# Kernel optimization log

Measured on AMD Instinct MI355X. Metric: run time of the kernel, lower is better.

Reference implementation:

```python
"""Hybrid bidirectional encoder trunk (4 interleaved layers) applied to two request groups with shared weights.

Layer i uses token mixer (i mod 3): 0 = chunked gMLP spatial gating, 1 = differential attention with partial rotary,
2 = grouped 2-D Fourier mixing. Every layer: macaron half-step SwiGLU -> token mixer -> memory cross-attention ->
macaron half-step SwiGLU, each sub-layer wrapped in sandwich RMSNorm (pre-norm on input, post-norm on output before
the residual add).

Inputs : x_prompt (BATCH, SEQ, D_MODEL), x_sample (DEC_BATCH, DEC_SEQ, D_MODEL),
         mem_prompt (BATCH, 256, D_MODEL), mem_sample (DEC_BATCH, 256, D_MODEL), then weights.
Outputs: (y_prompt (BATCH, SEQ, D_MODEL), y_sample (DEC_BATCH, DEC_SEQ, D_MODEL)).
"""
import math
import jax, jax.numpy as jnp
from jax import lax

D_MODEL = 2048
BATCH = 1
SEQ = 8192
DEPTH = 4
DEC_BATCH = 8
DEC_SEQ = 4096

N_MIXERS = 3
N_A_LAYERS = (DEPTH + 2) // 3
N_B_LAYERS = (DEPTH + 1) // 3
N_C_LAYERS = DEPTH // 3
N_MEM = 256
D_FF = 5504
CHUNK = 128
A_WIDTH = D_MODEL
A_GROUPS = 8
A_GROUP_DIM = A_WIDTH // A_GROUPS
B_HEADS = 8
B_HEAD_DIM = D_MODEL // (2 * B_HEADS)
B_VALUE_DIM = 2 * B_HEAD_DIM
ROT_DIM = B_HEAD_DIM // 4
ROPE_THETA = 500000.0
Q_BLOCK = 128
C_GROUPS = 8
C_GROUP_DIM = D_MODEL // C_GROUPS
X_HEADS = 4
X_HEAD_DIM = 128
X_WIDTH = X_HEADS * X_HEAD_DIM
NORM_EPS = 1e-6
SUBLN_EPS = 1e-5
LN_EPS = 1e-5


F32 = jnp.float32


def rmsnorm(x, g, eps=NORM_EPS):
    xf = x.astype(F32)
    y = xf * lax.rsqrt(jnp.mean(xf * xf, axis=-1, keepdims=True) + eps)
    return (y * g.astype(F32)).astype(x.dtype)


def layernorm(x, g, b, eps=LN_EPS):
    xf = x.astype(F32)
    mu = jnp.mean(xf, axis=-1, keepdims=True)
    xc = xf - mu
    var = jnp.mean(xc * xc, axis=-1, keepdims=True)
    return (xc * lax.rsqrt(var + eps) * g.astype(F32) + b.astype(F32)).astype(x.dtype)


def swiglu(x, w_gate, w_up, w_down):
    return (jax.nn.silu(x @ w_gate) * (x @ w_up)) @ w_down


def chunked_gmlp(xn, w_in, ln_g, ln_b, w_s, b_s, w_out):
    b, s, _ = xn.shape
    h = jax.nn.gelu(xn @ w_in, approximate=False)
    u, v = jnp.split(h, 2, axis=-1)
    v = layernorm(v, ln_g, ln_b)
    v = v.reshape(b, s // CHUNK, CHUNK, A_GROUPS, A_GROUP_DIM)
    mixed = jnp.einsum('gpq,bcqgd->bcpgd', w_s, v) + b_s.T[:, :, None]
    return (u * mixed.reshape(b, s, A_WIDTH)) @ w_out


def rotary_tables(s):
    inv_freq = 1.0 / (ROPE_THETA ** (jnp.arange(0, ROT_DIM, 2, dtype=F32) / ROT_DIM))
    ang = jnp.arange(s, dtype=F32)[:, None] * inv_freq[None, :]
    return jnp.cos(ang), jnp.sin(ang)


def partial_rotary(x, cos, sin):
    xf = x.astype(F32)
    half = ROT_DIM // 2
    x1 = xf[..., :half]
    x2 = xf[..., half:ROT_DIM]
    c = cos[None, :, None, None, :]
    sn = sin[None, :, None, None, :]
    out = jnp.concatenate([x1 * c - x2 * sn, x2 * c + x1 * sn, xf[..., ROT_DIM:]], axis=-1)
    return out.astype(x.dtype)


def diff_attention(xn, w_qkv, lam_q1, lam_k1, lam_q2, lam_k2, subln_g, w_out, layer_idx):
    b, s, _ = xn.shape
    q, k, v = jnp.split(xn @ w_qkv, 3, axis=-1)
    q = q.reshape(b, s, B_HEADS, 2, B_HEAD_DIM)
    k = k.reshape(b, s, B_HEADS, 2, B_HEAD_DIM)
    v = v.reshape(b, s, B_HEADS, B_VALUE_DIM)
    cos, sin = rotary_tables(s)
    q = partial_rotary(q, cos, sin) * (B_HEAD_DIM ** -0.5)
    k = partial_rotary(k, cos, sin)
    lam_init = 0.8 - 0.6 * math.exp(-0.3 * layer_idx)
    lam = (jnp.exp(jnp.sum(lam_q1.astype(F32) * lam_k1.astype(F32)))
           - jnp.exp(jnp.sum(lam_q2.astype(F32) * lam_k2.astype(F32))) + lam_init)
    q_blocks = jnp.moveaxis(q.reshape(b, s // Q_BLOCK, Q_BLOCK, B_HEADS, 2, B_HEAD_DIM), 1, 0)

    def attend(qb):
        scores = jnp.einsum('bqhcd,bkhcd->bhcqk', qb, k, preferred_element_type=F32)
        p = jax.nn.softmax(scores, axis=-1)
        diff = (p[:, :, 0] - lam * p[:, :, 1]).astype(v.dtype)
        return jnp.einsum('bhqk,bkhe->bqhe', diff, v)

    o = lax.map(attend, q_blocks)
    o = jnp.moveaxis(o, 0, 1).reshape(b, s, B_HEADS, B_VALUE_DIM)
    o = rmsnorm(o, subln_g, eps=SUBLN_EPS) * (1.0 - lam_init)
    return o.reshape(b, s, D_MODEL) @ w_out


def fourier_mix(xn, w_out):
    b, s, _ = xn.shape
    g = xn.reshape(b, s, C_GROUPS, C_GROUP_DIM).astype(F32)
    mixed = jnp.fft.fft2(g, axes=(1, 3), norm="ortho").real
    return mixed.reshape(b, s, D_MODEL).astype(xn.dtype) @ w_out


def memory_cross_attention(xn, mem_n, w_q, w_kv, w_out):
    b, s, _ = xn.shape
    m = mem_n.shape[1]
    q = (xn @ w_q).reshape(b, s, X_HEADS, X_HEAD_DIM) * (X_HEAD_DIM ** -0.5)
    k, v = jnp.split(mem_n @ w_kv, 2, axis=-1)
    k = k.reshape(b, m, X_HEADS, X_HEAD_DIM)
    v = v.reshape(b, m, X_HEADS, X_HEAD_DIM)
    scores = jnp.einsum('bqhd,bmhd->bhqm', q, k, preferred_element_type=F32)
    p = jax.nn.softmax(scores, axis=-1).astype(v.dtype)
    o = jnp.einsum('bhqm,bmhd->bqhd', p, v).reshape(b, s, X_WIDTH)
    return o @ w_out


def encoder_trunk(x, mem, p):
    for i in range(DEPTH):
        kind, slot = i % N_MIXERS, i // N_MIXERS
        h = rmsnorm(x, p["ln_pre"][i, 0])
        f = swiglu(h, p["ffn_w_gate"][i, 0], p["ffn_w_up"][i, 0], p["ffn_w_down"][i, 0])
        x = x + 0.5 * rmsnorm(f, p["ln_post"][i, 0])
        h = rmsnorm(x, p["ln_pre"][i, 1])
        if kind == 0:
            m = chunked_gmlp(h, p["a_w_in"][slot], p["a_ln_g"][slot], p["a_ln_b"][slot],
                             p["a_w_s"][slot], p["a_b_s"][slot], p["a_w_out"][slot])
        elif kind == 1:
            m = diff_attention(h, p["b_w_qkv"][slot], p["b_lam_q1"][slot], p["b_lam_k1"][slot],
                               p["b_lam_q2"][slot], p["b_lam_k2"][slot], p["b_subln"][slot],
                               p["b_w_out"][slot], i)
        else:
            m = fourier_mix(h, p["c_w_out"][slot])
        x = x + rmsnorm(m, p["ln_post"][i, 1])
        h = rmsnorm(x, p["ln_pre"][i, 2])
        mem_n = rmsnorm(mem, p["ln_mem"][i])
        c = memory_cross_attention(h, mem_n, p["x_w_q"][i], p["x_w_kv"][i], p["x_w_out"][i])
        x = x + rmsnorm(c, p["ln_post"][i, 2])
        h = rmsnorm(x, p["ln_pre"][i, 3])
        f = swiglu(h, p["ffn_w_gate"][i, 1], p["ffn_w_up"][i, 1], p["ffn_w_down"][i, 1])
        x = x + 0.5 * rmsnorm(f, p["ln_post"][i, 3])
    return x


def _normal(key, shape, scale):
    return jax.random.normal(key, shape, F32) * scale


def setup_inputs(seed: int = 0) -> dict:
    key = jax.random.key(seed)
    ks = jax.random.split(key, 27)
    D = D_MODEL
    return {
        "x_prompt": _normal(ks[0], (BATCH, SEQ, D), 1.0),
        "x_sample": _normal(ks[1], (DEC_BATCH, DEC_SEQ, D), 1.0),
        "mem_prompt": _normal(ks[2], (BATCH, N_MEM, D), 1.0),
        "mem_sample": _normal(ks[3], (DEC_BATCH, N_MEM, D), 1.0),
        "ln_pre": 1.0 + _normal(ks[4], (DEPTH, 4, D), 0.02),
        "ln_post": 1.0 + _normal(ks[5], (DEPTH, 4, D), 0.02),
        "ln_mem": 1.0 + _normal(ks[6], (DEPTH, D), 0.02),
        "ffn_w_gate": _normal(ks[7], (DEPTH, 2, D, D_FF), D ** -0.5),
        "ffn_w_up": _normal(ks[8], (DEPTH, 2, D, D_FF), D ** -0.5),
        "ffn_w_down": _normal(ks[9], (DEPTH, 2, D_FF, D), D_FF ** -0.5),
        "a_w_in": _normal(ks[10], (N_A_LAYERS, D, 2 * A_WIDTH), D ** -0.5),
        "a_ln_g": 1.0 + _normal(ks[11], (N_A_LAYERS, A_WIDTH), 0.02),
        "a_ln_b": _normal(ks[12], (N_A_LAYERS, A_WIDTH), 0.02),
        "a_w_s": _normal(ks[13], (N_A_LAYERS, A_GROUPS, CHUNK, CHUNK), CHUNK ** -0.5),
        "a_b_s": 1.0 + _normal(ks[14], (N_A_LAYERS, A_GROUPS, CHUNK), 0.02),
        "a_w_out": _normal(ks[15], (N_A_LAYERS, A_WIDTH, D), A_WIDTH ** -0.5),
        "b_w_qkv": _normal(ks[16], (N_B_LAYERS, D, 3 * D), D ** -0.5),
        "b_lam_q1": _normal(ks[17], (N_B_LAYERS, B_HEAD_DIM), 0.1),
        "b_lam_k1": _normal(ks[18], (N_B_LAYERS, B_HEAD_DIM), 0.1),
        "b_lam_q2": _normal(ks[19], (N_B_LAYERS, B_HEAD_DIM), 0.1),
        "b_lam_k2": _normal(ks[20], (N_B_LAYERS, B_HEAD_DIM), 0.1),
        "b_subln": 1.0 + _normal(ks[21], (N_B_LAYERS, B_VALUE_DIM), 0.02),
        "b_w_out": _normal(ks[22], (N_B_LAYERS, D, D), D ** -0.5),
        "c_w_out": _normal(ks[23], (N_C_LAYERS, D, D), D ** -0.5),
        "x_w_q": _normal(ks[24], (DEPTH, D, X_WIDTH), D ** -0.5),
        "x_w_kv": _normal(ks[25], (DEPTH, D, 2 * X_WIDTH), D ** -0.5),
        "x_w_out": _normal(ks[26], (DEPTH, X_WIDTH, D), X_WIDTH ** -0.5),
    }


def reference(x_prompt, x_sample, mem_prompt, mem_sample, ln_pre, ln_post, ln_mem,
              ffn_w_gate, ffn_w_up, ffn_w_down, a_w_in, a_ln_g, a_ln_b, a_w_s, a_b_s, a_w_out,
              b_w_qkv, b_lam_q1, b_lam_k1, b_lam_q2, b_lam_k2, b_subln, b_w_out, c_w_out,
              x_w_q, x_w_kv, x_w_out):
    params = {
        "ln_pre": ln_pre, "ln_post": ln_post, "ln_mem": ln_mem,
        "ffn_w_gate": ffn_w_gate, "ffn_w_up": ffn_w_up, "ffn_w_down": ffn_w_down,
        "a_w_in": a_w_in, "a_ln_g": a_ln_g, "a_ln_b": a_ln_b, "a_w_s": a_w_s, "a_b_s": a_b_s,
        "a_w_out": a_w_out,
        "b_w_qkv": b_w_qkv, "b_lam_q1": b_lam_q1, "b_lam_k1": b_lam_k1, "b_lam_q2": b_lam_q2,
        "b_lam_k2": b_lam_k2, "b_subln": b_subln, "b_w_out": b_w_out,
        "c_w_out": c_w_out,
        "x_w_q": x_w_q, "x_w_kv": x_w_kv, "x_w_out": x_w_out,
    }
    y_prompt = encoder_trunk(x_prompt, mem_prompt, params)
    y_sample = encoder_trunk(x_sample, mem_sample, params)
    return (y_prompt, y_sample)
```

## Files before the change

kernel.hip:

```cpp
#include <hip/hip_runtime.h>
#include <cstdio>
#include <cstdint>

#ifndef MK_PER_PHASE
#define MK_PER_PHASE 0
#endif

#define LAS __attribute__((address_space(3)))
#define GAS __attribute__((address_space(1)))
typedef unsigned short bf16_t;
typedef short bf16x8 __attribute__((ext_vector_type(8)));
typedef short s16x4 __attribute__((ext_vector_type(4)));
typedef float f32x2 __attribute__((ext_vector_type(2)));
typedef float f32x4 __attribute__((ext_vector_type(4)));
typedef float f32x16 __attribute__((ext_vector_type(16)));
typedef unsigned u32x2 __attribute__((ext_vector_type(2)));
typedef unsigned u32x4 __attribute__((ext_vector_type(4)));

constexpr int D = 2048, NTOK = 40960, NPROMPT = 8192, SSAMP = 4096, DFF = 5504, NMEMTOK = 2304, NLAYER = 4;
constexpr int NWAVES = 8, NTHREADS = 512;

constexpr size_t MiB = 1u << 20;
constexpr size_t WS_CTL = 0, CTL_ZERO_BYTES = 1 * MiB;
constexpr size_t WS_ROPE_COS = 1 * MiB, WS_ROPE_SIN = WS_ROPE_COS + 512 * 1024;
constexpr size_t WS_CS = 2 * MiB;
constexpr size_t WS_WSP = 2 * MiB + 512 * 1024;
constexpr size_t WS_STATS = 3 * MiB;
constexpr size_t WS_KV = 4 * MiB;
constexpr size_t WS_MEMN = 22 * MiB;
constexpr size_t WS_AWIN = 58 * MiB;
constexpr size_t WS_AWOUT = 90 * MiB;
constexpr size_t WS_BWQKV = 106 * MiB;
constexpr size_t WS_BWOUT = 130 * MiB;
constexpr size_t WS_CWOUT = 138 * MiB;
constexpr size_t WS_XWQ = 146 * MiB;
constexpr size_t WS_XWKV = 154 * MiB;
constexpr size_t WS_XWOUT = 170 * MiB;
constexpr size_t WS_W1 = 178 * MiB;
constexpr size_t WS_WD = 221 * MiB;
constexpr size_t WS_H = 244 * MiB;
constexpr size_t WS_A = 404 * MiB;
constexpr size_t WS_B = 884 * MiB;
constexpr size_t WS_END = 1204 * MiB;
constexpr int CW_BAR = 4096;

constexpr int RING_BYTES = 131072;
constexpr int MISC_OFF = RING_BYTES + 320;
constexpr int LDS_BYTES = 147456;

__device__ __forceinline__ unsigned f2bf(float f) { unsigned u = __builtin_bit_cast(unsigned, f); return (u + 0x7fffu + ((u >> 16) & 1u)) >> 16; }
__device__ __forceinline__ unsigned cvt_pk_bf16(float lo, float hi) { unsigned r; asm volatile("v_cvt_pk_bf16_f32 %0, %1, %2" : "=v"(r) : "v"(lo), "v"(hi)); return r; }
__device__ __forceinline__ float bf_lo(unsigned w) { return __builtin_bit_cast(float, w << 16); }
__device__ __forceinline__ float bf_hi(unsigned w) { return __builtin_bit_cast(float, w & 0xffff0000u); }
__device__ __forceinline__ float wave_sum(float v, int lane) {
#pragma unroll
    for (int o = 1; o < 64; o <<= 1) v += __builtin_bit_cast(float, __builtin_amdgcn_ds_bpermute((lane ^ o) << 2, __builtin_bit_cast(int, v)));
    return v;
}
__device__ __forceinline__ int lane_id_asm() { int l; asm volatile("v_mbcnt_lo_u32_b32 %0, -1, 0\n\tv_mbcnt_hi_u32_b32 %0, -1, %0" : "=v"(l)); return l; }
#define LDS_WAIT() asm volatile("s_waitcnt lgkmcnt(0)" ::: "memory")
#define VM_WAIT() asm volatile("s_waitcnt vmcnt(0)" ::: "memory")

namespace pg8 {
constexpr int BM = 256, BK = 64, HALF = 128, HTB = HALF * BK * 2, STAGE_BYTES = 8 * HTB, NXCD = 8, WGM = 8;
__host__ __device__ __forceinline__ int lds_byte(int r, int c) { const int st = (r >> 4) * 2 + (c >> 5), rr = r & 15, cc = c & 31, ob = rr * 64 + cc * 2; return st * 1024 + (ob ^ (((ob >> 9) & 1) << 5)); }
__host__ __device__ __forceinline__ void stage_rc(int b, int& R, int& C) { const int st = b / 1024, sb = b % 1024, swz = sb ^ (((sb >> 9) & 1) << 5); R = (st >> 1) * 16 + swz / 64; C = (st & 1) * 32 + (swz % 64) / 2; }
__host__ __device__ __forceinline__ int perm32(int rho) { const int n = rho >> 4, i = rho & 15; return 8 * (i >> 2) + 4 * n + (i & 3); }

struct Unit { int pm, pn, z, ldc; size_t offA, offB, offC; };

struct StdOrder {
    int nM, nN, nwg, G, c, ldc; size_t sA, sB, sCm, sCn;
    __device__ void init(int M, int N, int lda, int ldb, int ldc_, int G_, int c_, int cn = 256) { nM = M / BM; nN = N / BM; nwg = nM * nN; G = G_; c = c_; ldc = ldc_; sA = (size_t)BM * lda; sB = (size_t)BM * ldb; sCm = (size_t)BM * ldc_; sCn = (size_t)cn; }
    __device__ __forceinline__ bool next(int i, Unit& u) const {
        const long L = (long)i * G + c; if (L >= nwg) return false;
        int wgid = (int)L; { const int q = nwg / NXCD, r = nwg % NXCD, xcd = wgid % NXCD, off = wgid / NXCD; wgid = (xcd < r ? xcd * (q + 1) : r * (q + 1) + (xcd - r) * q) + off; }
        const int nig = WGM * nN, gid = wgid / nig, fm = gid * WGM, gsz = (nM - fm) < WGM ? (nM - fm) : WGM;
        u.pm = fm + ((wgid % nig) % gsz); u.pn = (wgid % nig) / gsz; u.z = 0; u.ldc = ldc;
        u.offA = (size_t)u.pm * sA; u.offB = (size_t)u.pn * sB; u.offC = (size_t)u.pm * sCm + (size_t)u.pn * sCn; return true;
    }
};
struct BatchOrder {
    int nM, nN, nZ, G, c, ldc; size_t sAm, sAz, sBn, sBz, sCm, sCn, sCz;
    __device__ __forceinline__ bool next(int i, Unit& u) const {
        const long L = (long)i * G + c; const int per = nM * nN; if (L >= (long)per * nZ) return false;
        const int z = (int)(L / per), r = (int)(L % per); u.z = z; u.pm = r % nM; u.pn = r / nM; u.ldc = ldc;
        u.offA = (size_t)u.pm * sAm + (size_t)z * sAz; u.offB = (size_t)u.pn * sBn + (size_t)z * sBz; u.offC = (size_t)u.pm * sCm + (size_t)u.pn * sCn + (size_t)z * sCz; return true;
    }
};
struct F1Order {
    int G, c;
    __device__ __forceinline__ bool next(int i, Unit& u) const {
        const long L = (long)i * G + c; if (L >= 2560) return false;
        const int g = (int)(L / 320), r = (int)(L % 320); u.z = g; u.pm = r & 1; u.pn = r >> 1;
        u.offA = (size_t)u.pm * 256 * 256; u.offB = (size_t)u.pn * 256 * 2048 + (size_t)g * 256;
        if (u.pn < 32) { u.ldc = 16384; u.offC = (size_t)(g * 256) * 16384 + (size_t)u.pm * 8192 + (size_t)u.pn * 256; }
        else { const int rr = u.pn - 32, bb = rr >> 4, s0 = (rr & 15) * 256; u.ldc = 8192; u.offC = (size_t)2048 * 16384 + (size_t)bb * 2048 * 8192 + (size_t)(g * 256) * 8192 + (size_t)u.pm * 4096 + s0; }
        return true;
    }
};

__device__ __forceinline__ f32x2 gelu_pk(f32x2 v) {
    const f32x2 av = __builtin_elementwise_abs(v), d = av * 0.2316418882f + 1.0f;
    f32x2 t; t.x = __builtin_amdgcn_rcpf(d.x); t.y = __builtin_amdgcn_rcpf(d.y);
    f32x2 q = t * 0.5307027145f + (-0.7265760135f); q = q * t + 0.7107068705f; q = q * t + (-0.142248368f); q = q * t + 0.127414796f; q = q * t;
    const f32x2 s = (v * v) * (-0.72134752044f);
    f32x2 e; e.x = __builtin_amdgcn_exp2f(s.x); e.y = __builtin_amdgcn_exp2f(s.y);
    const f32x2 m = v * (q * e), r = v - m;
    f32x2 o; o.x = v.x < 0.f ? m.x : r.x; o.y = v.y < 0.f ? m.y : r.y; return o;
}
template <int ACT  > struct EpiBf16 {
    bf16_t* O; float scale;
    __device__ __forceinline__ void operator()(const f32x4 (&acc)[2][2][4][2], const Unit& u, int wr, int wc, int fr, int fq) const {
        bf16_t* base = O + u.offC + (size_t)(wr * 64 + fr) * u.ldc + wc * 32 + 8 * fq;
#pragma unroll
        for (int ai = 0; ai < 2; ++ai)
#pragma unroll
            for (int m = 0; m < 4; ++m) { bf16_t* rowp = base + (size_t)(ai * HALF + m * 16) * u.ldc;
#pragma unroll
                for (int bj = 0; bj < 2; ++bj) { f32x4 v0 = acc[ai][bj][m][0], v1 = acc[ai][bj][m][1];
                    if (ACT == 1) { f32x2 a = gelu_pk((f32x2){v0[0], v0[1]}), b = gelu_pk((f32x2){v0[2], v0[3]}), c = gelu_pk((f32x2){v1[0], v1[1]}), d = gelu_pk((f32x2){v1[2], v1[3]});
                        v0 = (f32x4){a.x, a.y, b.x, b.y}; v1 = (f32x4){c.x, c.y, d.x, d.y}; }
                    v0 = v0 * scale; v1 = v1 * scale; u32x4 w; w.x = cvt_pk_bf16(v0[0], v0[1]); w.y = cvt_pk_bf16(v0[2], v0[3]); w.z = cvt_pk_bf16(v1[0], v1[1]); w.w = cvt_pk_bf16(v1[2], v1[3]);
                    *(u32x4*)(rowp + bj * HALF) = w; } }
    }
};
struct EpiSwiGLU {
    bf16_t* O;
    __device__ __forceinline__ void operator()(const f32x4 (&acc)[2][2][4][2], const Unit& u, int wr, int wc, int fr, int fq) const {
        bf16_t* base = O + (size_t)(u.pm * BM + wr * 64 + fr) * DFF + u.pn * 128 + wc * 32 + 8 * fq;
#pragma unroll
        for (int ai = 0; ai < 2; ++ai)
#pragma unroll
            for (int m = 0; m < 4; ++m) { bf16_t* rowp = base + (size_t)(ai * HALF + m * 16) * DFF; float r[8];
#pragma unroll
                for (int n = 0; n < 2; ++n)
#pragma unroll
                    for (int j = 0; j < 4; ++j) { const float g = acc[ai][0][m][n][j], up = acc[ai][1][m][n][j];
                        const float sg = g * __builtin_amdgcn_rcpf(1.0f + __builtin_amdgcn_exp2f(-1.4426950408889634f * g)); r[n * 4 + j] = sg * up; }
                u32x4 w; w.x = cvt_pk_bf16(r[0], r[1]); w.y = cvt_pk_bf16(r[2], r[3]); w.z = cvt_pk_bf16(r[4], r[5]); w.w = cvt_pk_bf16(r[6], r[7]);
                *(u32x4*)rowp = w; }
    }
};
struct EpiQKV {
    bf16_t* O; const float* cosT; const float* sinT;
    __device__ __forceinline__ void operator()(const f32x4 (&acc)[2][2][4][2], const Unit& u, int wr, int wc, int fr, int fq) const {
        const int row0 = u.pm * BM + wr * 64 + fr;
        bf16_t* base = O + (size_t)row0 * 6144 + u.pn * BM + wc * 32 + 8 * fq;
        const bool rot = (u.pn < 16) && (wc == 0);
        const float sgn = (fq < 2) ? -1.0f : 1.0f;
#pragma unroll
        for (int ai = 0; ai < 2; ++ai)
#pragma unroll
            for (int m = 0; m < 4; ++m) { const int row = row0 + ai * HALF + m * 16; bf16_t* rowp = base + (size_t)(ai * HALF + m * 16) * 6144;
                f32x4 cs[2], sn[2];
                if (rot) { const int pos = row < NPROMPT ? row : (row & (SSAMP - 1)); const int to = pos * 16 + 8 * (fq & 1);
                    cs[0] = *(const f32x4*)(cosT + to); cs[1] = *(const f32x4*)(cosT + to + 4); sn[0] = *(const f32x4*)(sinT + to); sn[1] = *(const f32x4*)(sinT + to + 4); }
#pragma unroll
                for (int bj = 0; bj < 2; ++bj) { f32x4 v0 = acc[ai][bj][m][0], v1 = acc[ai][bj][m][1];
                    if (rot) {
#pragma unroll
                        for (int j = 0; j < 4; ++j) { const unsigned b0 = __builtin_bit_cast(unsigned, v0[j]), b1 = __builtin_bit_cast(unsigned, v1[j]);
                            const auto r0 = __builtin_amdgcn_permlane32_swap(b0, b0, false, false); const auto r1 = __builtin_amdgcn_permlane32_swap(b1, b1, false, false);
                            const float p0 = __builtin_bit_cast(float, fq < 2 ? r0[1] : r0[0]), p1 = __builtin_bit_cast(float, fq < 2 ? r1[1] : r1[0]);
                            v0[j] = v0[j] * cs[0][j] + sgn * p0 * sn[0][j]; v1[j] = v1[j] * cs[1][j] + sgn * p1 * sn[1][j]; } }
                    u32x4 w; w.x = cvt_pk_bf16(v0[0], v0[1]); w.y = cvt_pk_bf16(v0[2], v0[3]); w.z = cvt_pk_bf16(v1[0], v1[1]); w.w = cvt_pk_bf16(v1[2], v1[3]);
                    *(u32x4*)(rowp + bj * HALF) = w; } }
    }
};

template <class Epi, class Sched>
__device__ __forceinline__ void gemm_phase(const int tid, LAS unsigned char* lds, const bf16_t* Abase, const bf16_t* Bbase, const int lda, const int ldb, const int nt, const Sched& S, const Epi& E) {
    const int wid = __builtin_amdgcn_readfirstlane(tid >> 6), lane = tid & 63, wr = wid >> 2, wc = wid & 3, fr = lane & 15, fq = lane >> 4;
    unsigned voffA[2], voffB[2];
#pragma unroll
    for (int i = 0; i < 2; ++i) { int R, C; stage_rc(tid * 16 + i * 8192, R, C); const int Rb = (R & ~31) + perm32(R & 31);
        voffA[i] = (unsigned)(R * lda + C) * 2u; voffB[i] = (unsigned)(Rb * ldb + C) * 2u; }
    const size_t kstep = (size_t)(BK * 2);
    const size_t hstepA = (size_t)HALF * lda * 2, hstepB = (size_t)HALF * ldb * 2;
    const unsigned ldsw = (unsigned)wid * 1024u;
    const int aoff = lds_byte(wr * 64 + fr, fq * 8), boff = lds_byte(wc * 32 + fr, fq * 8);
#define PG8_SA(b, h) (((b) * 2 + (h)) * HTB)
#define PG8_SB(b, h) ((4 + (b) * 2 + (h)) * HTB)
#define PG8_STAGE(bufoff, gbase, voff) do { _Pragma("unroll") for (int _i = 0; _i < 2; ++_i) \
        __builtin_amdgcn_global_load_lds((const unsigned*)((const char*)(gbase) + (voff)[_i]), (LAS unsigned*)(lds + (bufoff) + ldsw + _i * 8192), 16, 0, 0); } while (0)
#define PG8_LDA(dst, b, h) do { _Pragma("unroll") for (int m = 0; m < 4; ++m) _Pragma("unroll") for (int k = 0; k < 2; ++k) dst[m][k] = *(const LAS bf16x8*)(lds + PG8_SA(b, h) + aoff + m * 2048 + k * 1024); } while (0)
#define PG8_LDB(dst, b, h) do { _Pragma("unroll") for (int n = 0; n < 2; ++n) _Pragma("unroll") for (int k = 0; k < 2; ++k) dst[n][k] = *(const LAS bf16x8*)(lds + PG8_SB(b, h) + boff + n * 2048 + k * 1024); } while (0)
#define PG8_MMA(ai, bj, At, Bt) do { __builtin_amdgcn_s_setprio(1); _Pragma("unroll") for (int m = 0; m < 4; ++m) _Pragma("unroll") for (int n = 0; n < 2; ++n) _Pragma("unroll") for (int k = 0; k < 2; ++k) \
        acc[ai][bj][m][n] = __builtin_amdgcn_mfma_f32_16x16x32_bf16(Bt[n][k], At[m][k], acc[ai][bj][m][n], 0, 0, 0); __builtin_amdgcn_s_setprio(0); } while (0)
#define PG8_WAIT_V(n) asm volatile("s_waitcnt vmcnt(" #n ")" ::: "memory")
#define PG8_WAIT_L(n) asm volatile("s_waitcnt lgkmcnt(" #n ")" ::: "memory")
#define PG8_BAR __builtin_amdgcn_s_barrier()
#define PG8_SCHED __builtin_amdgcn_sched_barrier(0)
    Unit cur, nxt; int ui = 0;
    if (!S.next(0, cur)) return;
    f32x4 acc[2][2][4][2];
#pragma unroll
    for (int a = 0; a < 2; ++a)
#pragma unroll
        for (int b = 0; b < 2; ++b)
#pragma unroll
            for (int m = 0; m < 4; ++m)
#pragma unroll
                for (int n = 0; n < 2; ++n) acc[a][b][m][n] = (f32x4){0.f, 0.f, 0.f, 0.f};
    bf16x8 At[4][2], B0[2][2], B1[2][2];
    const char* cA = (const char*)(Abase + cur.offA); const char* cB = (const char*)(Bbase + cur.offB);
    PG8_STAGE(PG8_SB(0, 0), cB, voffB); PG8_STAGE(PG8_SB(0, 1), cB + hstepB, voffB); PG8_STAGE(PG8_SA(0, 0), cA, voffA); PG8_STAGE(PG8_SA(0, 1), cA + hstepA, voffA);
    if (wr == 1) PG8_BAR;
    PG8_WAIT_V(2); PG8_BAR;
    PG8_STAGE(PG8_SB(1, 0), cB + kstep, voffB); PG8_STAGE(PG8_SA(1, 0), cA + kstep, voffA); PG8_STAGE(PG8_SB(1, 1), cB + hstepB + kstep, voffB);
    PG8_WAIT_V(6); PG8_BAR;
    for (;;) {
        const bool has_next = S.next(ui + 1, nxt);
        const char* nA = has_next ? (const char*)(Abase + nxt.offA) : cA; const char* nB = has_next ? (const char*)(Bbase + nxt.offB) : cB;
        for (int t = 0; t < nt; t += 2) {
            const bool last = (t == nt - 2);
            const char* a1 = cA + (size_t)(t + 1) * kstep;
            const char* a2 = last ? nA : cA + (size_t)(t + 2) * kstep; const char* b2 = last ? nB : cB + (size_t)(t + 2) * kstep;
            const char* a3 = a2 + kstep; const char* b3 = b2 + kstep;
            PG8_LDB(B0, 0, 0); PG8_LDB(B1, 0, 1); PG8_SCHED; PG8_LDA(At, 0, 0); PG8_STAGE(PG8_SA(1, 1), a1 + hstepA, voffA);
            PG8_WAIT_V(8); PG8_WAIT_L(0); PG8_BAR; PG8_MMA(0, 0, At, B0); PG8_MMA(0, 1, At, B1); PG8_BAR; PG8_SCHED;
            PG8_LDA(At, 0, 1); PG8_STAGE(PG8_SB(0, 0), b2, voffB); PG8_STAGE(PG8_SB(0, 1), b2 + hstepB, voffB); PG8_STAGE(PG8_SA(0, 0), a2, voffA);
            PG8_WAIT_V(8); PG8_WAIT_L(0); PG8_BAR; PG8_MMA(1, 0, At, B0); PG8_MMA(1, 1, At, B1); PG8_BAR; PG8_SCHED;
            PG8_LDB(B0, 1, 0); PG8_LDB(B1, 1, 1); PG8_SCHED; PG8_LDA(At, 1, 0); PG8_STAGE(PG8_SA(0, 1), a2 + hstepA, voffA);
            PG8_WAIT_V(8); PG8_WAIT_L(0); PG8_BAR; PG8_MMA(0, 0, At, B0); PG8_MMA(0, 1, At, B1); PG8_BAR; PG8_SCHED;
            PG8_LDA(At, 1, 1); PG8_STAGE(PG8_SB(1, 0), b3, voffB); PG8_STAGE(PG8_SB(1, 1), b3 + hstepB, voffB); PG8_STAGE(PG8_SA(1, 0), a3, voffA);
            PG8_WAIT_V(8); PG8_WAIT_L(0); PG8_BAR; PG8_MMA(1, 0, At, B0); PG8_MMA(1, 1, At, B1); PG8_BAR; PG8_SCHED;
        }
        if (wr == 0) PG8_BAR;
        { const int ln2 = lane_id_asm(); E(acc, cur, wr, wc, ln2 & 15, ln2 >> 4); }
        if (!has_next) break;
#pragma unroll
        for (int a = 0; a < 2; ++a)
#pragma unroll
            for (int b = 0; b < 2; ++b)
#pragma unroll
                for (int m = 0; m < 4; ++m)
#pragma unroll
                    for (int n = 0; n < 2; ++n) acc[a][b][m][n] = (f32x4){0.f, 0.f, 0.f, 0.f};
        cur = nxt; cA = nA; cB = nB; ++ui;
        if (wr == 1) PG8_BAR;
    }
    PG8_WAIT_V(0);
    PG8_BAR;
#undef PG8_SA
#undef PG8_SB
#undef PG8_STAGE
#undef PG8_LDA
#undef PG8_LDB
#undef PG8_MMA
#undef PG8_WAIT_V
#undef PG8_WAIT_L
#undef PG8_BAR
#undef PG8_SCHED
}
}

namespace att {
constexpr int AD = 128, NW = 8, QBLK = 32, KVBLK = 64;
constexpr float SCALE = 0.088388347648318440f;
constexpr float THR = 8.f;
constexpr size_t SHM_V = KVBLK * AD * 2, SHM_K = KVBLK * AD * 2, SHM_ATTN = 2 * SHM_V + 2 * SHM_K + NW * 64 * 4;
#define KSWZ(row, colB) ((row) * 256 + ((colB) ^ (((row) & 7) << 4)))
#define SBAR() __builtin_amdgcn_sched_barrier(0)
__device__ __forceinline__ int crow(int r, int hi) { return (r & 3) + 8 * (r >> 2) + 4 * hi; }
__device__ __forceinline__ unsigned cvtpk(float lo, float hi) { unsigned r; asm volatile("v_cvt_pk_bf16_f32 %0, %1, %2" : "=v"(r) : "v"(lo), "v"(hi)); return r; }
__device__ __forceinline__ void partialSM(f32x16& p0, f32x16& p1, float& m_reg, float& mn, float& alpha) {
  constexpr float C = SCALE * 1.4426950408889634f;
  float pmax = p0[0]; for (int r = 1; r < 16; ++r) pmax = fmaxf(pmax, p0[r]); for (int r = 0; r < 16; ++r) pmax = fmaxf(pmax, p1[r]);
  { auto rr = __builtin_amdgcn_permlane32_swap(__float_as_uint(pmax), __float_as_uint(pmax), false, false);
    pmax = fmaxf(__uint_as_float(rr[0]), __uint_as_float(rr[1])); }
  if (__builtin_expect(__all(pmax - m_reg <= THR / SCALE), 1)) { mn = m_reg; alpha = 1.f; }
  else { mn = fmaxf(m_reg, pmax); alpha = __builtin_amdgcn_exp2f((m_reg - mn) * C); m_reg = mn; }
  float mnC = -mn * C;
  for (int r = 0; r < 16; ++r) p0[r] = fmaf(p0[r], C, mnC); for (int r = 0; r < 16; ++r) p1[r] = fmaf(p1[r], C, mnC);
  for (int r = 0; r < 16; ++r) p0[r] = __builtin_amdgcn_exp2f(p0[r]);
}
__device__ __forceinline__ void finishSM(f32x16& p0, f32x16& p1, float alpha, float& l_reg, bf16x8& pa0, bf16x8& pa1, bf16x8& pa2, bf16x8& pa3) {
  for (int r = 0; r < 16; ++r) p1[r] = __builtin_amdgcn_exp2f(p1[r]);
  float ps = 0; for (int r = 0; r < 16; ++r) ps += p0[r]; for (int r = 0; r < 16; ++r) ps += p1[r];
  { auto rr = __builtin_amdgcn_permlane32_swap(__float_as_uint(ps), __float_as_uint(ps), false, false);
    ps = __uint_as_float(rr[0]) + __uint_as_float(rr[1]); }
  l_reg = l_reg * alpha + ps;
#define PK4(P, BASE, OUT) do { unsigned a0 = cvtpk(P[BASE + 0], P[BASE + 1]), a1 = cvtpk(P[BASE + 2], P[BASE + 3]);   \
    unsigned b0 = cvtpk(P[BASE + 4], P[BASE + 5]), b1 = cvtpk(P[BASE + 6], P[BASE + 7]);                              \
    auto r0 = __builtin_amdgcn_permlane32_swap(a0, b0, false, false); auto r1 = __builtin_amdgcn_permlane32_swap(a1, b1, false, false); \
    u32x4 w = {r0[0], r1[0], r0[1], r1[1]}; OUT = *reinterpret_cast<bf16x8*>(&w); } while (0)
  PK4(p0, 0, pa0); PK4(p0, 8, pa1); PK4(p1, 0, pa2); PK4(p1, 8, pa3);
#undef PK4
}
__device__ __forceinline__ void qkt(f32x16& p0, f32x16& p1, const bf16_t* Ks, const bf16x8* qr, int r32, int hi) {
  p0 = f32x16{}; p1 = f32x16{};
  for (int d0 = 0; d0 < 8; ++d0) { int cb = (d0 * 16 + hi * 8) * 2;
    bf16x8 b0 = *reinterpret_cast<const bf16x8*>((const char*)Ks + KSWZ(r32, cb));
    bf16x8 b1 = *reinterpret_cast<const bf16x8*>((const char*)Ks + KSWZ(32 + r32, cb));
    p0 = __builtin_amdgcn_mfma_f32_32x32x16_bf16(b0, qr[d0], p0, 0, 0, 0);
    p1 = __builtin_amdgcn_mfma_f32_32x32x16_bf16(b1, qr[d0], p1, 0, 0, 0); }
}
__device__ __forceinline__ int v_st(int k, int c) { const int kk = (k & ~0xC) | ((k & 4) << 1) | ((k & 8) >> 1); return ((kk >> 3) * 4 + (c >> 5)) * 512 + ((kk & 7) * 32 + (c & 31)) * 2; }
__device__ __forceinline__ int v_rd_base(int lane) { return ((lane & 3) << 3) | (((lane >> 2) & 3) << 6) | (((lane >> 4) & 1) << 5) | (((lane >> 5) & 1) << 8); }
constexpr int v_rd_off(int d0, int ks, int half) { return d0 * 512 + ks * 4096 + half * 2048; }
template <int OFF> __device__ __forceinline__ s16x4 tr_read(int vb) {
  s16x4 r; asm volatile("ds_read_b64_tr_b16 %0, %1 offset:%2" : "=&v"(r) : "v"(vb), "i"(OFF) : "memory"); return r;
}
template <int D0> __device__ __forceinline__ void pv_one(f32x16& od, int vb, bf16x8 pa0, bf16x8 pa1, bf16x8 pa2, bf16x8 pa3) {
  const s16x4 l0 = tr_read<v_rd_off(D0, 0, 0)>(vb), h0 = tr_read<v_rd_off(D0, 0, 1)>(vb), l1 = tr_read<v_rd_off(D0, 1, 0)>(vb), h1 = tr_read<v_rd_off(D0, 1, 1)>(vb);
  const s16x4 l2 = tr_read<v_rd_off(D0, 2, 0)>(vb), h2 = tr_read<v_rd_off(D0, 2, 1)>(vb), l3 = tr_read<v_rd_off(D0, 3, 0)>(vb), h3 = tr_read<v_rd_off(D0, 3, 1)>(vb);
  asm volatile("s_waitcnt lgkmcnt(0)" ::: "memory"); SBAR();
#define PK(L, H) (bf16x8){L[0], L[1], L[2], L[3], H[0], H[1], H[2], H[3]}
  od = __builtin_amdgcn_mfma_f32_32x32x16_bf16(pa0, PK(l0, h0), od, 0, 0, 0);
  od = __builtin_amdgcn_mfma_f32_32x32x16_bf16(pa1, PK(l1, h1), od, 0, 0, 0);
  od = __builtin_amdgcn_mfma_f32_32x32x16_bf16(pa2, PK(l2, h2), od, 0, 0, 0);
  od = __builtin_amdgcn_mfma_f32_32x32x16_bf16(pa3, PK(l3, h3), od, 0, 0, 0);
#undef PK
}
__device__ __forceinline__ void pv_d0(f32x16* o, int vb, bf16x8 pa0, bf16x8 pa1, bf16x8 pa2, bf16x8 pa3) {
  pv_one<0>(o[0], vb, pa0, pa1, pa2, pa3); pv_one<1>(o[1], vb, pa0, pa1, pa2, pa3); pv_one<2>(o[2], vb, pa0, pa1, pa2, pa3); pv_one<3>(o[3], vb, pa0, pa1, pa2, pa3);
}
template <int LDQ, int LDK, int LDO>
__device__ __forceinline__ void attn_dense_body(const int tid, const bf16_t* __restrict__ Qb, const bf16_t* __restrict__ Kh, const bf16_t* __restrict__ Vh, bf16_t* __restrict__ Ob, int seq, char* lds) {
  constexpr int SDEPTH = 2;
  const int wid = tid >> 6, lane = tid & 63, r32 = lane & 31, hi = lane >> 5;
  bf16_t* V_lds = (bf16_t*)lds; bf16_t* K_lds = (bf16_t*)(lds + 2 * SHM_V);
  float* ws = (float*)(lds + 2 * SHM_V + 2 * SHM_K) + wid * 64; float* li_l = ws; float* al_l = ws + 32;
  float m_reg = -1e30f, l_reg = 0; f32x16 o[4] = {}; bf16x8 qr[8];
  const bf16_t* Qw = Qb + (long)(wid * QBLK + r32) * LDQ + hi * 8;
#pragma unroll
  for (int d0 = 0; d0 < 8; ++d0) qr[d0] = *reinterpret_cast<const bf16x8*>(Qw + d0 * 16);
  const int sr = tid >> 4, sc = (tid & 15) * 8, vst0 = v_st(sr, sc), vst1 = v_st(32 + sr, sc);
  const int vb0 = (int)(uintptr_t)V_lds + v_rd_base(lane);
  struct { bf16x8 vs0, vs1, ks0, ks1; } sr_[SDEPTH];
#define LD8(p) (*reinterpret_cast<const bf16x8*>(p))
#define SLOAD(i, k0) do { sr_[i].vs0 = LD8(&Vh[(long)((k0) + sr) * LDK + sc]); sr_[i].vs1 = LD8(&Vh[(long)((k0) + 32 + sr) * LDK + sc]); \
    sr_[i].ks0 = LD8(&Kh[(long)((k0) + sr) * LDK + sc]); sr_[i].ks1 = LD8(&Kh[(long)((k0) + 32 + sr) * LDK + sc]); } while (0)
#define SWRITE(b, i) do { *(bf16x8*)((char*)V_lds + (b) * SHM_V + vst0) = sr_[i].vs0;          \
    *(bf16x8*)((char*)V_lds + (b) * SHM_V + vst1) = sr_[i].vs1; int kc = sc * 2;               \
    *(bf16x8*)((char*)K_lds + (b) * SHM_K + KSWZ(sr, kc)) = sr_[i].ks0;                       \
    *(bf16x8*)((char*)K_lds + (b) * SHM_K + KSWZ(32 + sr, kc)) = sr_[i].ks1; } while (0)
#define SWAIT() do { asm volatile("s_waitcnt vmcnt(4)" ::: "memory"); } while (0)
#define RESC(a) do { if (__any((a) < 1.f)) { if (hi == 0) al_l[r32] = (a); asm volatile("s_waitcnt lgkmcnt(0)" ::: "memory"); \
    for (int d = 0; d < 4; ++d) for (int r = 0; r < 16; ++r) o[d][r] *= al_l[crow(r, hi)]; } } while (0)
  f32x16 pA0, pA1, pB0, pB1; float mnA, mnB, alA, alB; bf16x8 pa0, pa1, pa2, pa3; const int NT = seq / KVBLK;
  constexpr int SE = 0, SO = SDEPTH - 1;
  SLOAD(SE, 0); asm volatile("s_waitcnt vmcnt(0)" ::: "memory"); SWRITE(0, SE); __syncthreads();
  qkt(pA0, pA1, K_lds, qr, r32, hi); partialSM(pA0, pA1, m_reg, mnA, alA);
  SLOAD(SO, KVBLK); if (2 < NT) SLOAD(SE, 2 * KVBLK);
  SWAIT(); SWRITE(1, SO); __syncthreads();
  for (int j = 1; j + 1 < NT; j += 2) {
    SBAR(); qkt(pB0, pB1, (bf16_t*)((char*)K_lds + SHM_K), qr, r32, hi);
    finishSM(pA0, pA1, alA, l_reg, pa0, pa1, pa2, pa3); SBAR();
    SLOAD(SO, (j + SDEPTH) * KVBLK); SBAR();
    pv_d0(o, vb0, pa0, pa1, pa2, pa3); partialSM(pB0, pB1, m_reg, mnB, alB);
    __syncthreads(); SWAIT(); SWRITE(0, SE);
    RESC(alB); __syncthreads();
    SBAR(); qkt(pA0, pA1, K_lds, qr, r32, hi);
    finishSM(pB0, pB1, alB, l_reg, pa0, pa1, pa2, pa3); SBAR();
    if (j + 3 < NT) SLOAD(SE, (j + 1 + SDEPTH) * KVBLK); SBAR();
    pv_d0(o, vb0 + (int)SHM_V, pa0, pa1, pa2, pa3); partialSM(pA0, pA1, m_reg, mnA, alA);
    __syncthreads(); SWAIT(); SWRITE(1, SO);
    RESC(alA); __syncthreads();
  }
  SBAR(); qkt(pB0, pB1, (bf16_t*)((char*)K_lds + SHM_K), qr, r32, hi);
  finishSM(pA0, pA1, alA, l_reg, pa0, pa1, pa2, pa3); SBAR();
  pv_d0(o, vb0, pa0, pa1, pa2, pa3); partialSM(pB0, pB1, m_reg, mnB, alB);
  __syncthreads(); RESC(alB);
  finishSM(pB0, pB1, alB, l_reg, pa0, pa1, pa2, pa3); SBAR();
  pv_d0(o, vb0 + (int)SHM_V, pa0, pa1, pa2, pa3);
  if (hi == 0) li_l[r32] = l_reg; asm volatile("s_waitcnt lgkmcnt(0)" ::: "memory");
  float rli[16];
#pragma unroll
  for (int r = 0; r < 16; ++r) rli[r] = __builtin_amdgcn_rcpf(li_l[crow(r, hi)]);
  bf16_t* Ow = Ob + (long)(wid * QBLK) * LDO;
#pragma unroll
  for (int r = 0; r < 16; ++r) { int orow = crow(r, hi);
    for (int d0 = 0; d0 < 4; ++d0) Ow[(long)orow * LDO + d0 * 32 + r32] = (bf16_t)f2bf(o[d0][r] * rli[r]); }
#undef LD8
#undef SLOAD
#undef SWRITE
#undef SWAIT
#undef RESC
}
}

#define XB_TMO      128
#define XB_XCNT(j)  (256  + 64 * (j))
#define XB_XSUB(j)  (1280 + 64 * (j))
#define XB_XGEN(j)  (2304 + 64 * (j))
#define XB_TOP      3328
#define XB_TOPGEN   3392
#define XCD_BAR_WORDS 3456
#define XB_SPIN_CAP (1u << 18)
__device__ __forceinline__ unsigned xb_ld(unsigned* p)              { return __hip_atomic_load(p, __ATOMIC_RELAXED, __HIP_MEMORY_SCOPE_AGENT); }
__device__ __forceinline__ unsigned xb_add(unsigned* p, unsigned v) { return __hip_atomic_fetch_add(p, v, __ATOMIC_RELAXED, __HIP_MEMORY_SCOPE_AGENT); }
__device__ __forceinline__ unsigned xb_xcc_id() { return (unsigned)__builtin_amdgcn_s_getreg((3 << 11) | 20) & 0xFu; }
#define XB_SPIN(cond, bar) do { unsigned _sp = 0; while (cond) { __builtin_amdgcn_s_sleep(1); \
    if ((++_sp & 255u) == 0u) { if (xb_ld(&(bar)[XB_TMO])) break; if (_sp > XB_SPIN_CAP) { atomicAdd(&(bar)[XB_TMO], 1u); break; } } } } while (0)
struct XcdBarrier { unsigned* bar; unsigned x; volatile LAS unsigned* st; };
__device__ __forceinline__ XcdBarrier xcd_barrier_post(unsigned* bar, volatile LAS unsigned* st) {
    XcdBarrier b; b.bar = bar; b.x = xb_xcc_id(); b.st = st;
    if (threadIdx.x == 0) (void)xb_add(&bar[XB_XCNT(b.x)], 1u);
    return b;
}
__device__ __forceinline__ void xcd_barrier_complete(unsigned* bar, unsigned x, unsigned& nloc, unsigned& nx) {
    const unsigned G = gridDim.x * gridDim.y * gridDim.z;
    unsigned sum, cnt, mine, sp = 0u;
    for (;;) {
        sum = 0u; cnt = 0u; mine = 0u;
#pragma unroll
        for (unsigned j = 0; j < 16; ++j) { const unsigned c = xb_ld(&bar[XB_XCNT(j)]); sum += c; cnt += (c > 0u) ? 1u : 0u; mine = (j == x) ? c : mine; }
        if (sum == G) break;
        __builtin_amdgcn_s_sleep(1);
        if ((++sp & 255u) == 0u) { if (xb_ld(&bar[XB_TMO])) break; if (sp > XB_SPIN_CAP) { atomicAdd(&bar[XB_TMO], 1u); break; } }
    }
    nloc = mine > 0u ? mine : 1u; nx = cnt > 0u ? cnt : 1u;
}
__device__ __forceinline__ void xcd_barrier(const XcdBarrier& b) {
    asm volatile("s_waitcnt vmcnt(0)" ::: "memory");
    __syncthreads();
    if (threadIdx.x == 0) {
        unsigned* bar = b.bar;
        __builtin_amdgcn_s_waitcnt(0);
        unsigned nloc = b.st[0], nx = b.st[1];
        if (nloc == 0u) { xcd_barrier_complete(bar, b.x, nloc, nx); b.st[0] = nloc; b.st[1] = nx; }
        const unsigned old = xb_add(&bar[XB_XSUB(b.x)], 1u);
        const unsigned gen = old / nloc;
        if (old + 1u == (gen + 1u) * nloc) {
            __builtin_amdgcn_fence(__ATOMIC_RELEASE, "agent");
            asm volatile("s_waitcnt vmcnt(0)" ::: "memory");
            const unsigned og = xb_add(&bar[XB_TOP], 1u);
            const unsigned tg = og / nx;
            if (og + 1u == (tg + 1u) * nx) xb_add(&bar[XB_TOPGEN], 1u);
            else XB_SPIN(xb_ld(&bar[XB_TOPGEN]) == tg, bar);
            __builtin_amdgcn_fence(__ATOMIC_ACQUIRE, "agent");
            xb_add(&bar[XB_XGEN(b.x)], 1u);
            asm volatile("s_waitcnt vmcnt(0)" ::: "memory");
        } else {
            XB_SPIN(xb_ld(&bar[XB_XGEN(b.x)]) == gen, bar);
            __builtin_amdgcn_fence(__ATOMIC_ACQUIRE, "agent");
            asm volatile("s_waitcnt vmcnt(0)" ::: "memory");
        }
    }
    __syncthreads();
}

__device__ __forceinline__ void transpose_item(const float* W, int K, int N, bf16_t* WT, int mode, LAS float* scr, int item, int lane) {
    const int nblk = N / 32, kb = item / nblk, nb = item % nblk, k0 = 64 * kb, n0 = 32 * nb;
    const int r0 = mode == 0 ? n0 : ((n0 >> 7) * 256 + (n0 & 127) + (mode == 2 ? 128 : 0));
#pragma unroll 8
    for (int i = 0; i < 32; ++i) { const int kk = 2 * i + (lane >> 5); scr[kk * 33 + (lane & 31)] = W[(size_t)(k0 + kk) * N + n0 + (lane & 31)]; }
    LDS_WAIT(); asm volatile("" ::: "memory");
    const int c = lane & 7;
#pragma unroll
    for (int j = 0; j < 4; ++j) { const int n = (lane >> 3) + 8 * j; const LAS float* s = scr + (8 * c) * 33 + n;
        u32x4 o; o.x = cvt_pk_bf16(s[0 * 33], s[1 * 33]); o.y = cvt_pk_bf16(s[2 * 33], s[3 * 33]); o.z = cvt_pk_bf16(s[4 * 33], s[5 * 33]); o.w = cvt_pk_bf16(s[6 * 33], s[7 * 33]);
        *(GAS u32x4*)(WT + (size_t)(r0 + n) * K + k0 + 8 * c) = o; }
    LDS_WAIT(); asm volatile("" ::: "memory");
}
__device__ __forceinline__ void transpose_matrix(const float* W, int K, int N, bf16_t* WT, int mode, LAS float* scr, int gw, int NGW, int lane, int& base) {
    const int n = (K / 64) * (N / 32);
    int first = (gw - base % NGW + NGW) % NGW;
    for (int it = first; it < n; it += NGW) transpose_item(W, K, N, WT, mode, scr, it, lane);
    base += n;
}
__device__ __forceinline__ void convert_ffn_weights(const float* Wg, const float* Wu, const float* Wd, bf16_t* W1, bf16_t* WD, LAS float* scr, int gw, int NGW, int lane) {
    int base = 0;
    transpose_matrix(Wg, D, DFF, W1, 1, scr, gw, NGW, lane, base);
    transpose_matrix(Wu, D, DFF, W1, 2, scr, gw, NGW, lane, base);
    transpose_matrix(Wd, DFF, D, WD, 0, scr, gw, NGW, lane, base);
}

template <bool FIRST, bool HAS_F, bool HAS_H>
__device__ __forceinline__ void rowpass(const float* xp, const float* xs, float* xout, const bf16_t* f, bf16_t* hout, const float* gpost, const float* gpre, float scale, int gw, int NGW, int lane) {
    f32x4 gp[8], gn[8];
#pragma unroll
    for (int j = 0; j < 8; ++j) { gp[j] = HAS_F ? *(const f32x4*)(gpost + 256 * j + 4 * lane) : (f32x4){0.f, 0.f, 0.f, 0.f}; gn[j] = HAS_H ? *(const f32x4*)(gpre + 256 * j + 4 * lane) : (f32x4){0.f, 0.f, 0.f, 0.f}; }
    for (int row = gw; row < NTOK; row += NGW) {
        const float* xrow = FIRST ? (row < NPROMPT ? xp + (size_t)row * D : xs + (size_t)(row - NPROMPT) * D) : xout + (size_t)row * D;
        const GAS f32x4* xr = (const GAS f32x4*)xrow + lane;
        f32x4 x[8];
#pragma unroll
        for (int j = 0; j < 8; ++j) x[j] = xr[64 * j];
        if (HAS_F) {
            const GAS u32x2* fr = (const GAS u32x2*)(f + (size_t)row * D) + lane; u32x2 fv[8];
#pragma unroll
            for (int j = 0; j < 8; ++j) fv[j] = fr[64 * j];
            float ss = 0.f; f32x4 ff[8];
#pragma unroll
            for (int j = 0; j < 8; ++j) { ff[j] = (f32x4){bf_lo(fv[j].x), bf_hi(fv[j].x), bf_lo(fv[j].y), bf_hi(fv[j].y)}; ss += (ff[j].x * ff[j].x + ff[j].y * ff[j].y) + (ff[j].z * ff[j].z + ff[j].w * ff[j].w); }
            const float r = rsqrtf(wave_sum(ss, lane) * (1.0f / D) + 1e-6f) * scale;
#pragma unroll
            for (int j = 0; j < 8; ++j) x[j] = x[j] + ff[j] * r * gp[j];
        }
        GAS f32x4* xo = (GAS f32x4*)(xout + (size_t)row * D) + lane;
#pragma unroll
        for (int j = 0; j < 8; ++j) xo[64 * j] = x[j];
        if (HAS_H) {
            float s2 = 0.f;
#pragma unroll
            for (int j = 0; j < 8; ++j) s2 += (x[j].x * x[j].x + x[j].y * x[j].y) + (x[j].z * x[j].z + x[j].w * x[j].w);
            const float r2 = rsqrtf(wave_sum(s2, lane) * (1.0f / D) + 1e-6f);
            GAS u32x2* ho = (GAS u32x2*)(hout + (size_t)row * D) + lane;
#pragma unroll
            for (int j = 0; j < 8; ++j) { const f32x4 v = x[j] * r2 * gn[j]; u32x2 w; w.x = cvt_pk_bf16(v.x, v.y); w.y = cvt_pk_bf16(v.z, v.w); ho[64 * j] = w; }
        }
    }
}

__device__ __forceinline__ void sincos_d(double x, double& s, double& c) {
    const double n = rint(x * 0.63661977236758134308);
    double r = x - n * 1.57079632679489655800e+00; r = r - n * 6.12323399573676603587e-17;
    const long long q = (long long)n;
    const double r2 = r * r;
    double sp = -7.6471637318198164759e-13;
    sp = sp * r2 + 1.6059043836821614599e-10; sp = sp * r2 - 2.5052108385441718775e-08; sp = sp * r2 + 2.7557319223985890653e-06; sp = sp * r2 - 1.9841269841269841270e-04;
    sp = sp * r2 + 8.3333333333333333333e-03; sp = sp * r2 - 1.6666666666666666667e-01; const double sr = r + r * r2 * sp;
    double cp = 4.7794773323873852974e-14;
    cp = cp * r2 - 1.1470745597729724714e-11; cp = cp * r2 + 2.0876756987868098979e-09; cp = cp * r2 - 2.7557319223985890653e-07; cp = cp * r2 + 2.4801587301587301587e-05;
    cp = cp * r2 - 1.3888888888888888889e-03; cp = cp * r2 + 4.1666666666666666667e-02; cp = cp * r2 - 0.5; const double cr = 1.0 + r2 * cp;
    const int qq = (int)(q & 3);
    s = (qq == 0) ? sr : (qq == 1) ? cr : (qq == 2) ? -sr : -cr;
    c = (qq == 0) ? cr : (qq == 1) ? -sr : (qq == 2) ? -cr : sr;
}

struct Args { const float* in[27]; float* out; unsigned char* ws; int ph_lo, ph_hi; };
static_assert(sizeof(Args) == 29 * 8 + 8, "Args has no padding");

__host__ __device__ constexpr int mixer_phases(int kind) { return kind == 1 ? 4 : (kind == 0 ? 3 : 2); }
__host__ __device__ constexpr int total_phases() {
    int n = 2;
    for (int l = 0; l < NLAYER; ++l) n += 3 + mixer_phases(l % 3) + 2 + 4 + 3;
    return n;
}

typedef const __attribute__((address_space(4))) Args* KArgsP;
__global__ void __launch_bounds__(NTHREADS, 2) trunk_fwd(Args args) {
    extern __shared__ __attribute__((aligned(16))) unsigned char lds_raw[];
    LAS unsigned char* const lds = (LAS unsigned char*)lds_raw;
    volatile LAS unsigned* const MISC = (volatile LAS unsigned*)(lds + MISC_OFF);
    const int G = gridDim.x, bx = blockIdx.x;
    const int vcu = (G % 8 == 0) ? (bx % 8) * (G / 8) + bx / 8 : bx;
    const int NGW = G * NWAVES;
    const int wave_s = __builtin_amdgcn_readfirstlane((int)threadIdx.x >> 6);
    for (int u = threadIdx.x; u < (LDS_BYTES - RING_BYTES) / 4; u += NTHREADS) ((LAS unsigned*)(lds + RING_BYTES))[u] = 0u;
    __syncthreads();
    const int lo = args.ph_lo, hi = args.ph_hi;
    if (hi - lo > 1) (void)xcd_barrier_post((unsigned*)(args.ws + WS_CTL) + CW_BAR, MISC + 8);

    int ph = 0;
#define PH_BEGIN if (ph >= lo && ph < hi) { \
        KArgsP ap = (KArgsP)__builtin_amdgcn_kernarg_segment_ptr(); asm volatile("" : "+s"(ap)); \
        const int wave = wave_s; const int tid = wave_s * 64 + lane_id_asm(); \
        const int lane = tid & 63; const int gw = vcu * NWAVES + wave; \
        unsigned char* const ws = ap->ws; (void)lane; (void)gw; (void)ws;
#define PH_END } if (ph >= lo && ph + 1 < hi) { KArgsP ap2 = (KArgsP)__builtin_amdgcn_kernarg_segment_ptr(); asm volatile("" : "+s"(ap2)); \
        XcdBarrier b_; b_.bar = (unsigned*)(ap2->ws + WS_CTL) + CW_BAR; b_.x = xb_xcc_id(); b_.st = MISC + 8; xcd_barrier(b_); } ++ph;
#define WSP(T, OFF) ((T*)(ws + (OFF)))

    PH_BEGIN
        LAS float* scr = (LAS float*)(lds + wave * 16384);
        const float* a_w_in = ap->in[10]; const float* a_w_out = ap->in[15];
        int base = 0;
        for (int s = 0; s < 2; ++s) transpose_matrix(a_w_in + (size_t)s * D * 4096, D, 4096, WSP(bf16_t, WS_AWIN) + (size_t)s * 4096 * D, 0, scr, gw, NGW, lane, base);
        for (int s = 0; s < 2; ++s) transpose_matrix(a_w_out + (size_t)s * D * D, D, D, WSP(bf16_t, WS_AWOUT) + (size_t)s * D * D, 0, scr, gw, NGW, lane, base);
        transpose_matrix(ap->in[16], D, 6144, WSP(bf16_t, WS_BWQKV), 0, scr, gw, NGW, lane, base);
        transpose_matrix(ap->in[22], D, D, WSP(bf16_t, WS_BWOUT), 0, scr, gw, NGW, lane, base);
        transpose_matrix(ap->in[23], D, D, WSP(bf16_t, WS_CWOUT), 0, scr, gw, NGW, lane, base);
        for (int l = 0; l < NLAYER; ++l) {
            transpose_matrix(ap->in[24] + (size_t)l * D * 512, D, 512, WSP(bf16_t, WS_XWQ) + (size_t)l * 512 * D, 0, scr, gw, NGW, lane, base);
            transpose_matrix(ap->in[25] + (size_t)l * D * 1024, D, 1024, WSP(bf16_t, WS_XWKV) + (size_t)l * 1024 * D, 0, scr, gw, NGW, lane, base);
            transpose_matrix(ap->in[26] + (size_t)l * 512 * D, 512, D, WSP(bf16_t, WS_XWOUT) + (size_t)l * D * 512, 0, scr, gw, NGW, lane, base);
        }
        convert_ffn_weights(ap->in[7], ap->in[8], ap->in[9], WSP(bf16_t, WS_W1), WSP(bf16_t, WS_WD), scr, gw, NGW, lane);
        rowpass<true, false, true>(ap->in[0], ap->in[1], ap->out, nullptr, WSP(bf16_t, WS_H), nullptr, ap->in[4], 1.f, gw, NGW, lane);
        { const float* mem_prompt = ap->in[2]; const float* mem_sample = ap->in[3]; const float* ln_mem = ap->in[6]; bf16_t* MEMN = WSP(bf16_t, WS_MEMN);
        for (int idx = gw; idx < NLAYER * NMEMTOK; idx += NGW) { const int l = idx / NMEMTOK, r = idx % NMEMTOK;
            const float* src = r < 256 ? mem_prompt + (size_t)r * D : mem_sample + (size_t)(r - 256) * D;
            const GAS f32x4* xr = (const GAS f32x4*)src + lane; f32x4 x[8]; float s2 = 0.f;
#pragma unroll
            for (int j = 0; j < 8; ++j) { x[j] = xr[64 * j]; s2 += (x[j].x * x[j].x + x[j].y * x[j].y) + (x[j].z * x[j].z + x[j].w * x[j].w); }
            const float r2 = rsqrtf(wave_sum(s2, lane) * (1.0f / D) + 1e-6f);
            GAS u32x2* ho = (GAS u32x2*)(MEMN + ((size_t)l * NMEMTOK + r) * D) + lane;
#pragma unroll
            for (int j = 0; j < 8; ++j) { const f32x4 g = *(const f32x4*)(ln_mem + l * D + 256 * j + 4 * lane); const f32x4 v = x[j] * r2 * g; u32x2 w; w.x = cvt_pk_bf16(v.x, v.y); w.y = cvt_pk_bf16(v.z, v.w); ho[64 * j] = w; } } }
        { float* ropeC = WSP(float, WS_ROPE_COS); float* ropeS = WSP(float, WS_ROPE_SIN); bf16_t* csT = WSP(bf16_t, WS_CS); bf16_t* wspT = WSP(bf16_t, WS_WSP); const float* a_w_s = ap->in[13];
        const int gt = vcu * NTHREADS + tid, NGT = G * NTHREADS;
        for (int idx = gt; idx < 8192 * 16; idx += NGT) { const int pos = idx >> 4, j = idx & 15;
            const float invf = (float)exp(-13.122363377404328 * (double)j * 0.0625);
            const float ang = (float)pos * invf; double s, c; sincos_d((double)ang, s, c); ropeC[idx] = (float)c; ropeS[idx] = (float)s; }
        for (int idx = gt; idx < 512 * 256; idx += NGT) { const int lp = idx >> 8, cch = idx & 255, l = lp & 255; const float fr = (float)((l * cch) & 255) * (1.0f / 256.0f);
            csT[idx] = (bf16_t)f2bf(lp < 256 ? __builtin_amdgcn_cosf(fr) : __builtin_amdgcn_sinf(fr)); }
        for (int idx = gt; idx < 2 * 8 * 128 * 128; idx += NGT) wspT[idx] = (bf16_t)f2bf(a_w_s[idx]); }
    PH_END

    PH_BEGIN
        pg8::BatchOrder S; S.nM = 9; S.nN = 4; S.nZ = NLAYER; S.G = G; S.c = bx; S.ldc = 1024;
        S.sAm = (size_t)256 * D; S.sAz = (size_t)NMEMTOK * D; S.sBn = (size_t)256 * D; S.sBz = (size_t)1024 * D; S.sCm = (size_t)256 * 1024; S.sCn = 256; S.sCz = (size_t)NMEMTOK * 1024;
        pg8::EpiBf16<0> E{WSP(bf16_t, WS_KV), 1.f};
        pg8::gemm_phase(tid, lds, WSP(bf16_t, WS_MEMN), WSP(bf16_t, WS_XWKV), D, D, D / 64, S, E);
    PH_END

    for (int hl = 0; hl < 2 * NLAYER; ++hl) {
        const int layer = hl >> 1, which = hl & 1;
        PH_BEGIN
            pg8::StdOrder S; S.init(NTOK, 2 * DFF, D, D, DFF, G, bx);
            pg8::EpiSwiGLU E{WSP(bf16_t, WS_A)};
            pg8::gemm_phase(tid, lds, WSP(bf16_t, WS_H), WSP(bf16_t, WS_W1), D, D, D / 64, S, E);
        PH_END
        PH_BEGIN
            pg8::StdOrder S; S.init(NTOK, D, DFF, DFF, D, G, bx);
            pg8::EpiBf16<0> E{WSP(bf16_t, WS_H), 1.f};
            pg8::gemm_phase(tid, lds, WSP(bf16_t, WS_A), WSP(bf16_t, WS_WD), DFF, DFF, DFF / 64, S, E);
        PH_END
        PH_BEGIN
            const float* ln_pre = ap->in[4]; const float* ln_post = ap->in[5]; bf16_t* RH = WSP(bf16_t, WS_H);
            const float* gpost = ln_post + (size_t)(layer * 4 + (which ? 3 : 0)) * D;
            if (hl == 2 * NLAYER - 1) rowpass<false, true, false>(nullptr, nullptr, ap->out, RH, nullptr, gpost, nullptr, 0.5f, gw, NGW, lane);
            else { const float* gpre = which ? ln_pre + (size_t)((layer + 1) * 4 + 0) * D : ln_pre + (size_t)(layer * 4 + 1) * D;
                rowpass<false, true, true>(nullptr, nullptr, ap->out, RH, RH, gpost, gpre, 0.5f, gw, NGW, lane);
                const size_t wo = (size_t)(hl + 1) * D * DFF;
                convert_ffn_weights(ap->in[7] + wo, ap->in[8] + wo, ap->in[9] + wo, WSP(bf16_t, WS_W1), WSP(bf16_t, WS_WD), (LAS float*)(lds + wave * 16384), gw, NGW, lane); }
        PH_END
        if (which == 0) {
            const int kind = layer % 3, slot = layer / 3;
            if (kind == 0) {
                PH_BEGIN
                    pg8::StdOrder S; S.init(NTOK, 4096, D, D, 4096, G, bx);
                    pg8::EpiBf16<1> E{WSP(bf16_t, WS_A), 1.f};
                    pg8::gemm_phase(tid, lds, WSP(bf16_t, WS_H), WSP(bf16_t, WS_AWIN) + (size_t)slot * 4096 * D, D, D, D / 64, S, E);
                PH_END
                PH_BEGIN
                    const bf16_t* RA = WSP(bf16_t, WS_A); f32x2* vstats = WSP(f32x2, WS_STATS);
                    for (int row = gw; row < NTOK; row += NGW) {
                        const GAS u32x4* vr = (const GAS u32x4*)(RA + (size_t)row * 4096 + 2048) + lane; u32x4 v[4]; float s = 0.f;
#pragma unroll
                        for (int j = 0; j < 4; ++j) { v[j] = vr[64 * j]; s += (bf_lo(v[j].x) + bf_hi(v[j].x)) + (bf_lo(v[j].y) + bf_hi(v[j].y)) + (bf_lo(v[j].z) + bf_hi(v[j].z)) + (bf_lo(v[j].w) + bf_hi(v[j].w)); }
                        const float mean = wave_sum(s, lane) * (1.0f / 2048.0f); float q = 0.f;
#pragma unroll
                        for (int j = 0; j < 4; ++j) { const unsigned w4[4] = {v[j].x, v[j].y, v[j].z, v[j].w};
#pragma unroll
                            for (int k = 0; k < 4; ++k) { const float a = bf_lo(w4[k]) - mean, b = bf_hi(w4[k]) - mean; q += a * a + b * b; } }
                        const float rstd = rsqrtf(wave_sum(q, lane) * (1.0f / 2048.0f) + 1e-5f);
                        if (lane == 0) vstats[row] = (f32x2){mean, rstd};
                    }
                PH_END
                PH_BEGIN
                    using namespace att;
                    const bf16_t* RA = WSP(bf16_t, WS_A); bf16_t* RH = WSP(bf16_t, WS_H); const f32x2* vstats = WSP(f32x2, WS_STATS); const bf16_t* wspT = WSP(bf16_t, WS_WSP);
                    const float* a_b_s = ap->in[14];
                    const int r32 = lane & 31, hi2 = lane >> 5, pb = wave & 3, ch = wave >> 2;
                    const int sr = tid >> 4, sc = (tid & 15) * 8, vst0 = v_st(sr, sc), vst1 = v_st(32 + sr, sc);
                    const int vb0 = (int)(uintptr_t)(lds_raw) + v_rd_base(lane);
                    const float* lng = ap->in[11] + (size_t)slot * 2048; const float* lnb = ap->in[12] + (size_t)slot * 2048;
                    for (int un = vcu; un < 320 * 8; un += G) {
                        const int g = un & 7, ck = un >> 3; const int tok0 = ck * 128;
                        __syncthreads();
#pragma unroll
                        for (int hc = 0; hc < 2; ++hc) {
                            const int gc = g * 256 + hc * 128 + sc;
                            const f32x4 g0 = *(const f32x4*)(lng + gc), g1 = *(const f32x4*)(lng + gc + 4), b0 = *(const f32x4*)(lnb + gc), b1 = *(const f32x4*)(lnb + gc + 4);
#pragma unroll
                            for (int kt = 0; kt < 2; ++kt)
#pragma unroll
                                for (int rr = 0; rr < 2; ++rr) { const int q = kt * 64 + rr * 32 + sr; const int tok = tok0 + q;
                                    const u32x4 raw = *(const GAS u32x4*)(RA + (size_t)tok * 4096 + 2048 + gc); const f32x2 st = vstats[tok];
                                    f32x4 a = (f32x4){bf_lo(raw.x), bf_hi(raw.x), bf_lo(raw.y), bf_hi(raw.y)}, b = (f32x4){bf_lo(raw.z), bf_hi(raw.z), bf_lo(raw.w), bf_hi(raw.w)};
                                    a = (a - st.x) * st.y * g0 + b0; b = (b - st.x) * st.y * g1 + b1;
                                    u32x4 w; w.x = cvt_pk_bf16(a.x, a.y); w.y = cvt_pk_bf16(a.z, a.w); w.z = cvt_pk_bf16(b.x, b.y); w.w = cvt_pk_bf16(b.z, b.w);
                                    *(LAS u32x4*)(lds + (kt * 2 + hc) * 16384 + (rr ? vst1 : vst0)) = w; }
                        }
                        bf16x8 pa[2][4];
                        const bf16_t* wrow = wspT + ((size_t)(slot * 8 + g) * 128 + 32 * pb + r32) * 128 + 8 * hi2;
#pragma unroll
                        for (int kt = 0; kt < 2; ++kt)
#pragma unroll
                            for (int i = 0; i < 4; ++i) pa[kt][i] = *(const bf16x8*)(wrow + kt * 64 + 16 * i);
                        __syncthreads();
                        f32x16 o[4] = {};
                        pv_d0(o, vb0 + (0 * 2 + ch) * 16384, pa[0][0], pa[0][1], pa[0][2], pa[0][3]);
                        pv_d0(o, vb0 + (1 * 2 + ch) * 16384, pa[1][0], pa[1][1], pa[1][2], pa[1][3]);
#pragma unroll
                        for (int r = 0; r < 16; ++r) { const int p = 32 * pb + crow(r, hi2); const int tok = tok0 + p; const float bias = a_b_s[(size_t)(slot * 8 + g) * 128 + p];
#pragma unroll
                            for (int d0 = 0; d0 < 4; ++d0) { const int c = g * 256 + ch * 128 + d0 * 32 + r32;
                                const float uu = bf_lo((unsigned)RA[(size_t)tok * 4096 + c]);
                                RH[(size_t)tok * D + c] = (bf16_t)f2bf(uu * (o[d0][r] + bias)); } }
                    }
                    __syncthreads();
                PH_END
            } else if (kind == 1) {
                PH_BEGIN
                    pg8::StdOrder S; S.init(NTOK, 6144, D, D, 6144, G, bx);
                    pg8::EpiBf16<0> E{WSP(bf16_t, WS_A), 1.f};
                    pg8::gemm_phase(tid, lds, WSP(bf16_t, WS_H), WSP(bf16_t, WS_BWQKV), D, D, D / 64, S, E);
                PH_END
                PH_BEGIN
                    bf16_t* RA = WSP(bf16_t, WS_A); const float* ropeC = WSP(float, WS_ROPE_COS); const float* ropeS = WSP(float, WS_ROPE_SIN);
                    const int v = lane >> 1, half = lane & 1;
                    const int colbase = (v < 16 ? v * 128 : 2048 + (v - 16) * 128) + 8 * half;
                    for (int row = gw; row < NTOK; row += NGW) {
                        const int pos = row < NPROMPT ? row : (row & (SSAMP - 1));
                        GAS u32x4* p1 = (GAS u32x4*)(RA + (size_t)row * 6144 + colbase); GAS u32x4* p2 = (GAS u32x4*)(RA + (size_t)row * 6144 + colbase + 16);
                        const u32x4 a = *p1, b = *p2;
                        const f32x4 c0 = *(const f32x4*)(ropeC + pos * 16 + 8 * half), c1 = *(const f32x4*)(ropeC + pos * 16 + 8 * half + 4), s0 = *(const f32x4*)(ropeS + pos * 16 + 8 * half), s1 = *(const f32x4*)(ropeS + pos * 16 + 8 * half + 4);
                        const float x1[8] = {bf_lo(a.x), bf_hi(a.x), bf_lo(a.y), bf_hi(a.y), bf_lo(a.z), bf_hi(a.z), bf_lo(a.w), bf_hi(a.w)};
                        const float x2[8] = {bf_lo(b.x), bf_hi(b.x), bf_lo(b.y), bf_hi(b.y), bf_lo(b.z), bf_hi(b.z), bf_lo(b.w), bf_hi(b.w)};
                        const float cc[8] = {c0.x, c0.y, c0.z, c0.w, c1.x, c1.y, c1.z, c1.w}, sn[8] = {s0.x, s0.y, s0.z, s0.w, s1.x, s1.y, s1.z, s1.w};
                        float o1[8], o2[8];
#pragma unroll
                        for (int j = 0; j < 8; ++j) { o1[j] = x1[j] * cc[j] - x2[j] * sn[j]; o2[j] = x2[j] * cc[j] + x1[j] * sn[j]; }
                        *p1 = (u32x4){cvt_pk_bf16(o1[0], o1[1]), cvt_pk_bf16(o1[2], o1[3]), cvt_pk_bf16(o1[4], o1[5]), cvt_pk_bf16(o1[6], o1[7])};
                        *p2 = (u32x4){cvt_pk_bf16(o2[0], o2[1]), cvt_pk_bf16(o2[2], o2[3]), cvt_pk_bf16(o2[4], o2[5]), cvt_pk_bf16(o2[6], o2[7])};
                    }
                PH_END
                PH_BEGIN
                    const bf16_t* RA = WSP(bf16_t, WS_A); bf16_t* RB = WSP(bf16_t, WS_B);
                    for (int idx = vcu; idx < 5120; idx += G) {
                        int h16, vh, qb, seq; size_t t0;
                        if (idx < 1024) { const int i = idx >> 8, w = idx & 255; const int combo = (w >> 5) * 4 + i; qb = w & 31; h16 = combo >> 1; vh = combo & 1; t0 = 0; seq = NPROMPT; }
                        else { const int id2 = idx - 1024; h16 = id2 >> 8; const int w = id2 & 255; const int b = w >> 5, jj = w & 31; vh = jj >> 4; qb = jj & 15; t0 = (size_t)NPROMPT + (size_t)b * SSAMP; seq = SSAMP; }
                        const bf16_t* Q = RA + (t0 + qb * 256) * 6144 + h16 * 128; const bf16_t* K = RA + t0 * 6144 + 2048 + h16 * 128; const bf16_t* V = RA + t0 * 6144 + 4096 + (h16 >> 1) * 256 + vh * 128;
                        bf16_t* O = RB + (size_t)(h16 & 1) * NTOK * D + (t0 + qb * 256) * D + (h16 >> 1) * 256 + vh * 128;
                        const int tid2 = wave * 64 + lane_id_asm();
                        att::attn_dense_body<6144, 6144, 2048>(tid2, Q, K, V, O, seq, (char*)lds_raw); __syncthreads(); }
                PH_END
                PH_BEGIN
                    const float* b_lq1 = ap->in[17]; const float* b_lk1 = ap->in[18]; const float* b_lq2 = ap->in[19]; const float* b_lk2 = ap->in[20]; const float* b_subln = ap->in[21];
                    const float lam_init = 0.8f - 0.6f * expf(-0.3f * (float)layer);
                    float d1 = b_lq1[lane] * b_lk1[lane] + b_lq1[lane + 64] * b_lk1[lane + 64], d2 = b_lq2[lane] * b_lk2[lane] + b_lq2[lane + 64] * b_lk2[lane + 64];
                    const float lam = expf(wave_sum(d1, lane)) - expf(wave_sum(d2, lane)) + lam_init;
                    const f32x4 sg = *(const f32x4*)(b_subln + 4 * lane); const float osc = 1.0f - lam_init;
                    const bf16_t* O0 = WSP(bf16_t, WS_B); const bf16_t* O1 = O0 + (size_t)NTOK * D; bf16_t* RH = WSP(bf16_t, WS_H);
                    for (int row = gw; row < NTOK; row += NGW) {
                        const GAS u32x2* p0 = (const GAS u32x2*)(O0 + (size_t)row * D) + lane; const GAS u32x2* p1 = (const GAS u32x2*)(O1 + (size_t)row * D) + lane;
                        GAS u32x2* po = (GAS u32x2*)(RH + (size_t)row * D) + lane;
                        u32x2 a[8], b[8];
#pragma unroll
                        for (int j = 0; j < 8; ++j) { a[j] = p0[64 * j]; b[j] = p1[64 * j]; }
#pragma unroll
                        for (int j = 0; j < 8; ++j) { f32x4 dv = (f32x4){bf_lo(a[j].x) - lam * bf_lo(b[j].x), bf_hi(a[j].x) - lam * bf_hi(b[j].x), bf_lo(a[j].y) - lam * bf_lo(b[j].y), bf_hi(a[j].y) - lam * bf_hi(b[j].y)};
                            const float ss = wave_sum((dv.x * dv.x + dv.y * dv.y) + (dv.z * dv.z + dv.w * dv.w), lane); const float r = rsqrtf(ss * (1.0f / 256.0f) + 1e-5f) * osc;
                            dv = dv * r * sg; u32x2 w; w.x = cvt_pk_bf16(dv.x, dv.y); w.y = cvt_pk_bf16(dv.z, dv.w); po[64 * j] = w; }
                    }
                PH_END
            } else {
                PH_BEGIN
                    {
                        bf16_t* Tp = WSP(bf16_t, WS_B); bf16_t* Ts = Tp + (size_t)8192 * 16384;
                        const long gt = (long)vcu * NTHREADS + tid, NGT = (long)G * NTHREADS;
                        for (long it = gt; it < (long)8192 * 2048; it += NGT) { const int k = (int)(it >> 11), c8 = (int)(it & 2047), part = c8 >> 10, s0 = (c8 & 1023) * 8; unsigned w[4];
#pragma unroll
                            for (int e = 0; e < 4; ++e) { const float f0 = (float)((k * (s0 + 2 * e)) & 8191) * (1.0f / 8192.0f), f1 = (float)((k * (s0 + 2 * e + 1)) & 8191) * (1.0f / 8192.0f);
                                const float v0 = part ? -__builtin_amdgcn_sinf(f0) : __builtin_amdgcn_cosf(f0), v1 = part ? -__builtin_amdgcn_sinf(f1) : __builtin_amdgcn_cosf(f1); w[e] = cvt_pk_bf16(v0, v1); }
                            *(GAS u32x4*)(Tp + (size_t)k * 16384 + part * 8192 + s0) = (u32x4){w[0], w[1], w[2], w[3]}; }
                        for (long it = gt; it < (long)4096 * 1024; it += NGT) { const int k = (int)(it >> 10), c8 = (int)(it & 1023), part = c8 >> 9, s0 = (c8 & 511) * 8; unsigned w[4];
#pragma unroll
                            for (int e = 0; e < 4; ++e) { const float f0 = (float)((k * (s0 + 2 * e)) & 4095) * (1.0f / 4096.0f), f1 = (float)((k * (s0 + 2 * e + 1)) & 4095) * (1.0f / 4096.0f);
                                const float v0 = part ? -__builtin_amdgcn_sinf(f0) : __builtin_amdgcn_cosf(f0), v1 = part ? -__builtin_amdgcn_sinf(f1) : __builtin_amdgcn_cosf(f1); w[e] = cvt_pk_bf16(v0, v1); }
                            *(GAS u32x4*)(Ts + (size_t)k * 8192 + part * 4096 + s0) = (u32x4){w[0], w[1], w[2], w[3]}; }
                    }
                    pg8::F1Order S; S.G = G; S.c = bx;
                    pg8::EpiBf16<0> E{WSP(bf16_t, WS_A), 1.f};
                    pg8::gemm_phase(tid, lds, WSP(bf16_t, WS_CS), WSP(bf16_t, WS_H), 256, D, 4, S, E);
                PH_END
                PH_BEGIN
                    {   pg8::StdOrder S; S.init(NPROMPT, D, 16384, 16384, D, G, bx);
                        pg8::EpiBf16<0> E{WSP(bf16_t, WS_H), 6.9053396600248786e-04f};
                        pg8::gemm_phase(tid, lds, WSP(bf16_t, WS_B), WSP(bf16_t, WS_A), 16384, 16384, 256, S, E); }
                    {   pg8::BatchOrder S; S.nM = 16; S.nN = 8; S.nZ = 8; S.G = G; S.c = bx; S.ldc = D;
                        S.sAm = (size_t)256 * 8192; S.sAz = 0; S.sBn = (size_t)256 * 8192; S.sBz = (size_t)2048 * 8192; S.sCm = (size_t)256 * D; S.sCn = 256; S.sCz = (size_t)SSAMP * D;
                        pg8::EpiBf16<0> E{WSP(bf16_t, WS_H) + (size_t)NPROMPT * D, 9.765625e-04f};
                        pg8::gemm_phase(tid, lds, WSP(bf16_t, WS_B) + (size_t)8192 * 16384, WSP(bf16_t, WS_A) + (size_t)2048 * 16384, 8192, 8192, 128, S, E); }
                PH_END
            }
            PH_BEGIN
                const bf16_t* WOT = kind == 0 ? WSP(bf16_t, WS_AWOUT) + (size_t)slot * D * D : (kind == 1 ? WSP(bf16_t, WS_BWOUT) : WSP(bf16_t, WS_CWOUT));
                pg8::StdOrder S; S.init(NTOK, D, D, D, D, G, bx);
                pg8::EpiBf16<0> E{WSP(bf16_t, WS_A), 1.f};
                pg8::gemm_phase(tid, lds, WSP(bf16_t, WS_H), WOT, D, D, D / 64, S, E);
            PH_END
            PH_BEGIN
                rowpass<false, true, true>(nullptr, nullptr, ap->out, WSP(bf16_t, WS_A), WSP(bf16_t, WS_H), ap->in[5] + (size_t)(layer * 4 + 1) * D, ap->in[4] + (size_t)(layer * 4 + 2) * D, 1.0f, gw, NGW, lane);
            PH_END
            PH_BEGIN
                pg8::StdOrder S; S.init(NTOK, 512, D, D, 512, G, bx);
                pg8::EpiBf16<0> E{WSP(bf16_t, WS_A), 1.f};
                pg8::gemm_phase(tid, lds, WSP(bf16_t, WS_H), WSP(bf16_t, WS_XWQ) + (size_t)layer * 512 * D, D, D, D / 64, S, E);
            PH_END
            PH_BEGIN
                const bf16_t* QX = WSP(bf16_t, WS_A); bf16_t* OX = WSP(bf16_t, WS_A) + (size_t)NTOK * 512;
                const bf16_t* KVl = WSP(bf16_t, WS_KV) + (size_t)layer * NMEMTOK * 1024;
                for (int idx = vcu; idx < 640; idx += G) { const int tb = idx >> 2, head = idx & 3; const int bm = tb < 32 ? 0 : 1 + ((tb - 32) >> 4);
                    const bf16_t* Q = QX + (size_t)tb * 256 * 512 + head * 128; const bf16_t* K = KVl + (size_t)bm * 256 * 1024 + head * 128; const bf16_t* V = K + 512;
                    bf16_t* O = OX + (size_t)tb * 256 * 512 + head * 128;
                    const int tid2 = wave * 64 + lane_id_asm();
                    att::attn_dense_body<512, 1024, 512>(tid2, Q, K, V, O, 256, (char*)lds_raw); __syncthreads(); }
            PH_END
            PH_BEGIN
                pg8::StdOrder S; S.init(NTOK, D, 512, 512, D, G, bx);
                pg8::EpiBf16<0> E{WSP(bf16_t, WS_A) + (size_t)NTOK * 1024, 1.f};
                pg8::gemm_phase(tid, lds, WSP(bf16_t, WS_A) + (size_t)NTOK * 512, WSP(bf16_t, WS_XWOUT) + (size_t)layer * D * 512, 512, 512, 8, S, E);
            PH_END
            PH_BEGIN
                rowpass<false, true, true>(nullptr, nullptr, ap->out, WSP(bf16_t, WS_A) + (size_t)NTOK * 1024, WSP(bf16_t, WS_H), ap->in[5] + (size_t)(layer * 4 + 2) * D, ap->in[4] + (size_t)(layer * 4 + 3) * D, 1.0f, gw, NGW, lane);
            PH_END
        }
    }
#undef PH_BEGIN
#undef PH_END
#undef WSP
}

extern "C" void kernel_launch(void* const* d_in, const int* in_sizes, int n_in, void* d_out, int out_size, void* d_ws, size_t ws_size, hipStream_t stream) {
    static int grid = 0;
    if (grid == 0) {
        if (n_in != 27 || out_size != NTOK * D || ws_size < WS_END) { fprintf(stderr, "kernel_launch: unexpected shapes: n_in %d out %d ws %zu (need %zu)\n", n_in, out_size, ws_size, (size_t)WS_END); grid = -1; return; }
        int dev = 0, cus = 0, per_cu = 0;
        if (hipGetDevice(&dev) != hipSuccess || hipDeviceGetAttribute(&cus, hipDeviceAttributeMultiprocessorCount, dev) != hipSuccess) { grid = -1; return; }
        if (hipFuncSetAttribute((const void*)trunk_fwd, hipFuncAttributeMaxDynamicSharedMemorySize, LDS_BYTES) != hipSuccess) { fprintf(stderr, "kernel_launch: hipFuncSetAttribute failed\n"); grid = -1; return; }
        if (hipOccupancyMaxActiveBlocksPerMultiprocessor(&per_cu, (const void*)trunk_fwd, NTHREADS, LDS_BYTES) != hipSuccess || per_cu < 1) fprintf(stderr, "kernel_launch: occupancy query reports %d\n", per_cu);
        (void)hipGetLastError();
        grid = cus;
    }
    if (grid < 0) return;
    (void)hipMemsetAsync((char*)d_ws + WS_CTL, 0, CTL_ZERO_BYTES, stream);
    Args a{};
    for (int i = 0; i < 27; ++i) a.in[i] = (const float*)d_in[i];
    a.out = (float*)d_out; a.ws = (unsigned char*)d_ws;
    constexpr int NPH = total_phases();
#if MK_PER_PHASE
    for (int p = 0; p < NPH; ++p) { a.ph_lo = p; a.ph_hi = p + 1; hipLaunchKernelGGL(trunk_fwd, dim3(grid), dim3(NTHREADS), LDS_BYTES, stream, a); }
#else
    a.ph_lo = 0; a.ph_hi = NPH; hipLaunchKernelGGL(trunk_fwd, dim3(grid), dim3(NTHREADS), LDS_BYTES, stream, a);
#endif
    const hipError_t le = hipPeekAtLastError();
    if (le != hipSuccess) fprintf(stderr, "kernel_launch: launch failed: %s\n", hipGetErrorName(le));
}
```

Measured before the change: 29.39 ms.

## Fold pre-norm gains into weights and apply per-row rstd in GEMM epilogues

Pre-RMSNorm gains are multiplied into the transposed bf16 weights during conversion. The per-row inverse RMS is stored as a small float vector and applied in the GEMM epilogues (row scale for QKV, SwiGLU and cross-attn Q, column scale for the Fourier GEMM). The residual stream is now kept in bf16 in the workspace instead of fp32 in the output. This removes the normalized-activation write pass and halves residual traffic, but lowers residual precision. It also adds PROBE_ID-controlled phase repetition hooks, which are inactive by default, and reshuffles workspace buffers.

```diff
diff --git a/kernel.hip b/kernel.hip
--- a/kernel.hip
+++ b/kernel.hip
@@ -2,6 +2,10 @@
 #include <cstdio>
 #include <cstdint>
 
+#ifndef PROBE_ID
+#define PROBE_ID 0
+#endif
+#define PREP(k) for (int rep_ = 0; rep_ < ((PROBE_ID == (k)) ? 2 : 1); ++rep_)
 #ifndef MK_PER_PHASE
 #define MK_PER_PHASE 0
 #endif
@@ -23,9 +27,9 @@
 constexpr size_t MiB = 1u << 20;
 constexpr size_t WS_CTL = 0, CTL_ZERO_BYTES = 1 * MiB;
 constexpr size_t WS_ROPE_COS = 1 * MiB, WS_ROPE_SIN = WS_ROPE_COS + 512 * 1024;
-constexpr size_t WS_CS = 2 * MiB;
-constexpr size_t WS_WSP = 2 * MiB + 512 * 1024;
-constexpr size_t WS_STATS = 3 * MiB;
+constexpr size_t WS_WSP = 2 * MiB;
+constexpr size_t WS_STATS = 2 * MiB + 512 * 1024;
+constexpr size_t WS_RSTD = 3 * MiB;
 constexpr size_t WS_KV = 4 * MiB;
 constexpr size_t WS_MEMN = 22 * MiB;
 constexpr size_t WS_AWIN = 58 * MiB;
@@ -41,7 +45,8 @@
 constexpr size_t WS_H = 244 * MiB;
 constexpr size_t WS_A = 404 * MiB;
 constexpr size_t WS_B = 884 * MiB;
-constexpr size_t WS_END = 1204 * MiB;
+constexpr size_t WS_CS = 1204 * MiB;
+constexpr size_t WS_END = 1206 * MiB;
 constexpr int CW_BAR = 4096;
 
 constexpr int RING_BYTES = 131072;
@@ -93,7 +98,7 @@
     __device__ __forceinline__ bool next(int i, Unit& u) const {
         const long L = (long)i * G + c; if (L >= 2560) return false;
         const int g = (int)(L / 320), r = (int)(L % 320); u.z = g; u.pm = r & 1; u.pn = r >> 1;
-        u.offA = (size_t)u.pm * 256 * 256; u.offB = (size_t)u.pn * 256 * 2048 + (size_t)g * 256;
+        u.offA = (size_t)g * 512 * 256 + (size_t)u.pm * 256 * 256; u.offB = (size_t)u.pn * 256 * 2048 + (size_t)g * 256;
         if (u.pn < 32) { u.ldc = 16384; u.offC = (size_t)(g * 256) * 16384 + (size_t)u.pm * 8192 + (size_t)u.pn * 256; }
         else { const int rr = u.pn - 32, bb = rr >> 4, s0 = (rr & 15) * 256; u.ldc = 8192; u.offC = (size_t)2048 * 16384 + (size_t)bb * 2048 * 8192 + (size_t)(g * 256) * 8192 + (size_t)u.pm * 4096 + s0; }
         return true;
@@ -109,63 +114,44 @@
     const f32x2 m = v * (q * e), r = v - m;
     f32x2 o; o.x = v.x < 0.f ? m.x : r.x; o.y = v.y < 0.f ? m.y : r.y; return o;
 }
-template <int ACT  > struct EpiBf16 {
-    bf16_t* O; float scale;
+template <int ACT  , int SM = 0> struct EpiBf16 {
+    bf16_t* O; float scale; const float* rs;
     __device__ __forceinline__ void operator()(const f32x4 (&acc)[2][2][4][2], const Unit& u, int wr, int wc, int fr, int fq) const {
         bf16_t* base = O + u.offC + (size_t)(wr * 64 + fr) * u.ldc + wc * 32 + 8 * fq;
+        f32x4 cs0[2], cs1[2];
+        if (SM == 2) {
+#pragma unroll
+            for (int bj = 0; bj < 2; ++bj) { const float* p = rs + u.pn * BM + bj * HALF + wc * 32 + 8 * fq; cs0[bj] = *(const f32x4*)p; cs1[bj] = *(const f32x4*)(p + 4); } }
 #pragma unroll
         for (int ai = 0; ai < 2; ++ai)
 #pragma unroll
             for (int m = 0; m < 4; ++m) { bf16_t* rowp = base + (size_t)(ai * HALF + m * 16) * u.ldc;
-#pragma unroll
-                for (int bj = 0; bj < 2; ++bj) { f32x4 v0 = acc[ai][bj][m][0], v1 = acc[ai][bj][m][1];
+                float rsc = scale; if (SM == 1) rsc = rs[u.pm * BM + ai * HALF + wr * 64 + m * 16 + fr] * scale;
+#pragma unroll
+                for (int bj = 0; bj < 2; ++bj) { f32x4 v0 = acc[ai][bj][m][0] * rsc, v1 = acc[ai][bj][m][1] * rsc;
+                    if (SM == 2) { v0 = v0 * cs0[bj]; v1 = v1 * cs1[bj]; }
                     if (ACT == 1) { f32x2 a = gelu_pk((f32x2){v0[0], v0[1]}), b = gelu_pk((f32x2){v0[2], v0[3]}), c = gelu_pk((f32x2){v1[0], v1[1]}), d = gelu_pk((f32x2){v1[2], v1[3]});
                         v0 = (f32x4){a.x, a.y, b.x, b.y}; v1 = (f32x4){c.x, c.y, d.x, d.y}; }
-                    v0 = v0 * scale; v1 = v1 * scale; u32x4 w; w.x = cvt_pk_bf16(v0[0], v0[1]); w.y = cvt_pk_bf16(v0[2], v0[3]); w.z = cvt_pk_bf16(v1[0], v1[1]); w.w = cvt_pk_bf16(v1[2], v1[3]);
+                    u32x4 w; w.x = cvt_pk_bf16(v0[0], v0[1]); w.y = cvt_pk_bf16(v0[2], v0[3]); w.z = cvt_pk_bf16(v1[0], v1[1]); w.w = cvt_pk_bf16(v1[2], v1[3]);
                     *(u32x4*)(rowp + bj * HALF) = w; } }
     }
 };
 struct EpiSwiGLU {
-    bf16_t* O;
+    bf16_t* O; const float* rs;
     __device__ __forceinline__ void operator()(const f32x4 (&acc)[2][2][4][2], const Unit& u, int wr, int wc, int fr, int fq) const {
         bf16_t* base = O + (size_t)(u.pm * BM + wr * 64 + fr) * DFF + u.pn * 128 + wc * 32 + 8 * fq;
 #pragma unroll
         for (int ai = 0; ai < 2; ++ai)
 #pragma unroll
             for (int m = 0; m < 4; ++m) { bf16_t* rowp = base + (size_t)(ai * HALF + m * 16) * DFF; float r[8];
+                const float rsc = rs[u.pm * BM + ai * HALF + wr * 64 + m * 16 + fr];
 #pragma unroll
                 for (int n = 0; n < 2; ++n)
 #pragma unroll
-                    for (int j = 0; j < 4; ++j) { const float g = acc[ai][0][m][n][j], up = acc[ai][1][m][n][j];
+                    for (int j = 0; j < 4; ++j) { const float g = acc[ai][0][m][n][j] * rsc, up = acc[ai][1][m][n][j] * rsc;
                         const float sg = g * __builtin_amdgcn_rcpf(1.0f + __builtin_amdgcn_exp2f(-1.4426950408889634f * g)); r[n * 4 + j] = sg * up; }
                 u32x4 w; w.x = cvt_pk_bf16(r[0], r[1]); w.y = cvt_pk_bf16(r[2], r[3]); w.z = cvt_pk_bf16(r[4], r[5]); w.w = cvt_pk_bf16(r[6], r[7]);
                 *(u32x4*)rowp = w; }
-    }
-};
-struct EpiQKV {
-    bf16_t* O; const float* cosT; const float* sinT;
-    __device__ __forceinline__ void operator()(const f32x4 (&acc)[2][2][4][2], const Unit& u, int wr, int wc, int fr, int fq) const {
-        const int row0 = u.pm * BM + wr * 64 + fr;
-        bf16_t* base = O + (size_t)row0 * 6144 + u.pn * BM + wc * 32 + 8 * fq;
-        const bool rot = (u.pn < 16) && (wc == 0);
-        const float sgn = (fq < 2) ? -1.0f : 1.0f;
-#pragma unroll
-        for (int ai = 0; ai < 2; ++ai)
-#pragma unroll
-            for (int m = 0; m < 4; ++m) { const int row = row0 + ai * HALF + m * 16; bf16_t* rowp = base + (size_t)(ai * HALF + m * 16) * 6144;
-                f32x4 cs[2], sn[2];
-                if (rot) { const int pos = row < NPROMPT ? row : (row & (SSAMP - 1)); const int to = pos * 16 + 8 * (fq & 1);
-                    cs[0] = *(const f32x4*)(cosT + to); cs[1] = *(const f32x4*)(cosT + to + 4); sn[0] = *(const f32x4*)(sinT + to); sn[1] = *(const f32x4*)(sinT + to + 4); }
-#pragma unroll
-                for (int bj = 0; bj < 2; ++bj) { f32x4 v0 = acc[ai][bj][m][0], v1 = acc[ai][bj][m][1];
-                    if (rot) {
-#pragma unroll
-                        for (int j = 0; j < 4; ++j) { const unsigned b0 = __builtin_bit_cast(unsigned, v0[j]), b1 = __builtin_bit_cast(unsigned, v1[j]);
-                            const auto r0 = __builtin_amdgcn_permlane32_swap(b0, b0, false, false); const auto r1 = __builtin_amdgcn_permlane32_swap(b1, b1, false, false);
-                            const float p0 = __builtin_bit_cast(float, fq < 2 ? r0[1] : r0[0]), p1 = __builtin_bit_cast(float, fq < 2 ? r1[1] : r1[0]);
-                            v0[j] = v0[j] * cs[0][j] + sgn * p0 * sn[0][j]; v1[j] = v1[j] * cs[1][j] + sgn * p1 * sn[1][j]; } }
-                    u32x4 w; w.x = cvt_pk_bf16(v0[0], v0[1]); w.y = cvt_pk_bf16(v0[2], v0[3]); w.z = cvt_pk_bf16(v1[0], v1[1]); w.w = cvt_pk_bf16(v1[2], v1[3]);
-                    *(u32x4*)(rowp + bj * HALF) = w; } }
     }
 };
 
@@ -443,11 +429,11 @@
     __syncthreads();
 }
 
-__device__ __forceinline__ void transpose_item(const float* W, int K, int N, bf16_t* WT, int mode, LAS float* scr, int item, int lane) {
+__device__ __forceinline__ void transpose_item(const float* W, int K, int N, bf16_t* WT, int mode, const float* gk, LAS float* scr, int item, int lane) {
     const int nblk = N / 32, kb = item / nblk, nb = item % nblk, k0 = 64 * kb, n0 = 32 * nb;
     const int r0 = mode == 0 ? n0 : ((n0 >> 7) * 256 + (n0 & 127) + (mode == 2 ? 128 : 0));
 #pragma unroll 8
-    for (int i = 0; i < 32; ++i) { const int kk = 2 * i + (lane >> 5); scr[kk * 33 + (lane & 31)] = W[(size_t)(k0 + kk) * N + n0 + (lane & 31)]; }
+    for (int i = 0; i < 32; ++i) { const int kk = 2 * i + (lane >> 5); const float gv = gk ? gk[k0 + kk] : 1.0f; scr[kk * 33 + (lane & 31)] = W[(size_t)(k0 + kk) * N + n0 + (lane & 31)] * gv; }
     LDS_WAIT(); asm volatile("" ::: "memory");
     const int c = lane & 7;
 #pragma unroll
@@ -456,52 +442,55 @@
         *(GAS u32x4*)(WT + (size_t)(r0 + n) * K + k0 + 8 * c) = o; }
     LDS_WAIT(); asm volatile("" ::: "memory");
 }
-__device__ __forceinline__ void transpose_matrix(const float* W, int K, int N, bf16_t* WT, int mode, LAS float* scr, int gw, int NGW, int lane, int& base) {
+__device__ __forceinline__ void transpose_matrix(const float* W, int K, int N, bf16_t* WT, int mode, const float* gk, LAS float* scr, int gw, int NGW, int lane, int& base) {
     const int n = (K / 64) * (N / 32);
     int first = (gw - base % NGW + NGW) % NGW;
-    for (int it = first; it < n; it += NGW) transpose_item(W, K, N, WT, mode, scr, it, lane);
+    for (int it = first; it < n; it += NGW) transpose_item(W, K, N, WT, mode, gk, scr, it, lane);
     base += n;
 }
-__device__ __forceinline__ void convert_ffn_weights(const float* Wg, const float* Wu, const float* Wd, bf16_t* W1, bf16_t* WD, LAS float* scr, int gw, int NGW, int lane) {
+__device__ __forceinline__ void convert_ffn_weights(const float* Wg, const float* Wu, const float* Wd, const float* gk, bf16_t* W1, bf16_t* WD, LAS float* scr, int gw, int NGW, int lane) {
     int base = 0;
-    transpose_matrix(Wg, D, DFF, W1, 1, scr, gw, NGW, lane, base);
-    transpose_matrix(Wu, D, DFF, W1, 2, scr, gw, NGW, lane, base);
-    transpose_matrix(Wd, DFF, D, WD, 0, scr, gw, NGW, lane, base);
-}
-
-template <bool FIRST, bool HAS_F, bool HAS_H>
-__device__ __forceinline__ void rowpass(const float* xp, const float* xs, float* xout, const bf16_t* f, bf16_t* hout, const float* gpost, const float* gpre, float scale, int gw, int NGW, int lane) {
-    f32x4 gp[8], gn[8];
-#pragma unroll
-    for (int j = 0; j < 8; ++j) { gp[j] = HAS_F ? *(const f32x4*)(gpost + 256 * j + 4 * lane) : (f32x4){0.f, 0.f, 0.f, 0.f}; gn[j] = HAS_H ? *(const f32x4*)(gpre + 256 * j + 4 * lane) : (f32x4){0.f, 0.f, 0.f, 0.f}; }
+    transpose_matrix(Wg, D, DFF, W1, 1, gk, scr, gw, NGW, lane, base);
+    transpose_matrix(Wu, D, DFF, W1, 2, gk, scr, gw, NGW, lane, base);
+    transpose_matrix(Wd, DFF, D, WD, 0, nullptr, scr, gw, NGW, lane, base);
+}
+
+template <bool FIRST, bool LAST>
+__device__ __forceinline__ void rowpass(const float* xp, const float* xs, bf16_t* xb, float* xout, const bf16_t* f, float* rstd, const float* gpost, float scale, int gw, int NGW, int lane) {
+    f32x4 gp[4][2];
+#pragma unroll
+    for (int j = 0; j < 4; ++j) { gp[j][0] = FIRST ? (f32x4){0.f, 0.f, 0.f, 0.f} : *(const f32x4*)(gpost + 512 * j + 8 * lane); gp[j][1] = FIRST ? (f32x4){0.f, 0.f, 0.f, 0.f} : *(const f32x4*)(gpost + 512 * j + 8 * lane + 4); }
     for (int row = gw; row < NTOK; row += NGW) {
-        const float* xrow = FIRST ? (row < NPROMPT ? xp + (size_t)row * D : xs + (size_t)(row - NPROMPT) * D) : xout + (size_t)row * D;
-        const GAS f32x4* xr = (const GAS f32x4*)xrow + lane;
-        f32x4 x[8];
-#pragma unroll
-        for (int j = 0; j < 8; ++j) x[j] = xr[64 * j];
-        if (HAS_F) {
-            const GAS u32x2* fr = (const GAS u32x2*)(f + (size_t)row * D) + lane; u32x2 fv[8];
-#pragma unroll
-            for (int j = 0; j < 8; ++j) fv[j] = fr[64 * j];
-            float ss = 0.f; f32x4 ff[8];
-#pragma unroll
-            for (int j = 0; j < 8; ++j) { ff[j] = (f32x4){bf_lo(fv[j].x), bf_hi(fv[j].x), bf_lo(fv[j].y), bf_hi(fv[j].y)}; ss += (ff[j].x * ff[j].x + ff[j].y * ff[j].y) + (ff[j].z * ff[j].z + ff[j].w * ff[j].w); }
+        f32x4 x[4][2];
+        if (FIRST) { const float* xrow = row < NPROMPT ? xp + (size_t)row * D : xs + (size_t)(row - NPROMPT) * D;
+#pragma unroll
+            for (int j = 0; j < 4; ++j) { x[j][0] = *(const GAS f32x4*)(xrow + 512 * j + 8 * lane); x[j][1] = *(const GAS f32x4*)(xrow + 512 * j + 8 * lane + 4); }
+        } else {
+            u32x4 xv[4], fv[4];
+#pragma unroll
+            for (int j = 0; j < 4; ++j) { xv[j] = *(const GAS u32x4*)(xb + (size_t)row * D + 512 * j + 8 * lane); fv[j] = *(const GAS u32x4*)(f + (size_t)row * D + 512 * j + 8 * lane); }
+            float ss = 0.f; f32x4 ff[4][2];
+#pragma unroll
+            for (int j = 0; j < 4; ++j) { ff[j][0] = (f32x4){bf_lo(fv[j].x), bf_hi(fv[j].x), bf_lo(fv[j].y), bf_hi(fv[j].y)}; ff[j][1] = (f32x4){bf_lo(fv[j].z), bf_hi(fv[j].z), bf_lo(fv[j].w), bf_hi(fv[j].w)};
+                x[j][0] = (f32x4){bf_lo(xv[j].x), bf_hi(xv[j].x), bf_lo(xv[j].y), bf_hi(xv[j].y)}; x[j][1] = (f32x4){bf_lo(xv[j].z), bf_hi(xv[j].z), bf_lo(xv[j].w), bf_hi(xv[j].w)};
+#pragma unroll
+                for (int h = 0; h < 2; ++h) ss += (ff[j][h].x * ff[j][h].x + ff[j][h].y * ff[j][h].y) + (ff[j][h].z * ff[j][h].z + ff[j][h].w * ff[j][h].w); }
             const float r = rsqrtf(wave_sum(ss, lane) * (1.0f / D) + 1e-6f) * scale;
 #pragma unroll
-            for (int j = 0; j < 8; ++j) x[j] = x[j] + ff[j] * r * gp[j];
+            for (int j = 0; j < 4; ++j) { x[j][0] = x[j][0] + ff[j][0] * r * gp[j][0]; x[j][1] = x[j][1] + ff[j][1] * r * gp[j][1]; }
         }
-        GAS f32x4* xo = (GAS f32x4*)(xout + (size_t)row * D) + lane;
-#pragma unroll
-        for (int j = 0; j < 8; ++j) xo[64 * j] = x[j];
-        if (HAS_H) {
+        if (LAST) {
+#pragma unroll
+            for (int j = 0; j < 4; ++j) { *(GAS f32x4*)(xout + (size_t)row * D + 512 * j + 8 * lane) = x[j][0]; *(GAS f32x4*)(xout + (size_t)row * D + 512 * j + 8 * lane + 4) = x[j][1]; }
+        } else {
             float s2 = 0.f;
 #pragma unroll
-            for (int j = 0; j < 8; ++j) s2 += (x[j].x * x[j].x + x[j].y * x[j].y) + (x[j].z * x[j].z + x[j].w * x[j].w);
+            for (int j = 0; j < 4; ++j) { u32x4 w; w.x = cvt_pk_bf16(x[j][0].x, x[j][0].y); w.y = cvt_pk_bf16(x[j][0].z, x[j][0].w); w.z = cvt_pk_bf16(x[j][1].x, x[j][1].y); w.w = cvt_pk_bf16(x[j][1].z, x[j][1].w);
+                *(GAS u32x4*)(xb + (size_t)row * D + 512 * j + 8 * lane) = w;
+#pragma unroll
+                for (int h = 0; h < 2; ++h) s2 += (x[j][h].x * x[j][h].x + x[j][h].y * x[j][h].y) + (x[j][h].z * x[j][h].z + x[j][h].w * x[j][h].w); }
             const float r2 = rsqrtf(wave_sum(s2, lane) * (1.0f / D) + 1e-6f);
-            GAS u32x2* ho = (GAS u32x2*)(hout + (size_t)row * D) + lane;
-#pragma unroll
-            for (int j = 0; j < 8; ++j) { const f32x4 v = x[j] * r2 * gn[j]; u32x2 w; w.x = cvt_pk_bf16(v.x, v.y); w.y = cvt_pk_bf16(v.z, v.w); ho[64 * j] = w; }
+            if (lane == 0) rstd[row] = r2;
         }
     }
 }
@@ -558,20 +547,20 @@
 
     PH_BEGIN
         LAS float* scr = (LAS float*)(lds + wave * 16384);
-        const float* a_w_in = ap->in[10]; const float* a_w_out = ap->in[15];
+        const float* a_w_in = ap->in[10]; const float* a_w_out = ap->in[15]; const float* ln_pre = ap->in[4];
         int base = 0;
-        for (int s = 0; s < 2; ++s) transpose_matrix(a_w_in + (size_t)s * D * 4096, D, 4096, WSP(bf16_t, WS_AWIN) + (size_t)s * 4096 * D, 0, scr, gw, NGW, lane, base);
-        for (int s = 0; s < 2; ++s) transpose_matrix(a_w_out + (size_t)s * D * D, D, D, WSP(bf16_t, WS_AWOUT) + (size_t)s * D * D, 0, scr, gw, NGW, lane, base);
-        transpose_matrix(ap->in[16], D, 6144, WSP(bf16_t, WS_BWQKV), 0, scr, gw, NGW, lane, base);
-        transpose_matrix(ap->in[22], D, D, WSP(bf16_t, WS_BWOUT), 0, scr, gw, NGW, lane, base);
-        transpose_matrix(ap->in[23], D, D, WSP(bf16_t, WS_CWOUT), 0, scr, gw, NGW, lane, base);
+        for (int s = 0; s < 2; ++s) transpose_matrix(a_w_in + (size_t)s * D * 4096, D, 4096, WSP(bf16_t, WS_AWIN) + (size_t)s * 4096 * D, 0, ln_pre + (size_t)(3 * s * 4 + 1) * D, scr, gw, NGW, lane, base);
+        for (int s = 0; s < 2; ++s) transpose_matrix(a_w_out + (size_t)s * D * D, D, D, WSP(bf16_t, WS_AWOUT) + (size_t)s * D * D, 0, nullptr, scr, gw, NGW, lane, base);
+        transpose_matrix(ap->in[16], D, 6144, WSP(bf16_t, WS_BWQKV), 0, ln_pre + (size_t)(1 * 4 + 1) * D, scr, gw, NGW, lane, base);
+        transpose_matrix(ap->in[22], D, D, WSP(bf16_t, WS_BWOUT), 0, nullptr, scr, gw, NGW, lane, base);
+        transpose_matrix(ap->in[23], D, D, WSP(bf16_t, WS_CWOUT), 0, nullptr, scr, gw, NGW, lane, base);
         for (int l = 0; l < NLAYER; ++l) {
-            transpose_matrix(ap->in[24] + (size_t)l * D * 512, D, 512, WSP(bf16_t, WS_XWQ) + (size_t)l * 512 * D, 0, scr, gw, NGW, lane, base);
-            transpose_matrix(ap->in[25] + (size_t)l * D * 1024, D, 1024, WSP(bf16_t, WS_XWKV) + (size_t)l * 1024 * D, 0, scr, gw, NGW, lane, base);
-            transpose_matrix(ap->in[26] + (size_t)l * 512 * D, 512, D, WSP(bf16_t, WS_XWOUT) + (size_t)l * D * 512, 0, scr, gw, NGW, lane, base);
+            transpose_matrix(ap->in[24] + (size_t)l * D * 512, D, 512, WSP(bf16_t, WS_XWQ) + (size_t)l * 512 * D, 0, ln_pre + (size_t)(l * 4 + 2) * D, scr, gw, NGW, lane, base);
+            transpose_matrix(ap->in[25] + (size_t)l * D * 1024, D, 1024, WSP(bf16_t, WS_XWKV) + (size_t)l * 1024 * D, 0, nullptr, scr, gw, NGW, lane, base);
+            transpose_matrix(ap->in[26] + (size_t)l * 512 * D, 512, D, WSP(bf16_t, WS_XWOUT) + (size_t)l * D * 512, 0, nullptr, scr, gw, NGW, lane, base);
         }
-        convert_ffn_weights(ap->in[7], ap->in[8], ap->in[9], WSP(bf16_t, WS_W1), WSP(bf16_t, WS_WD), scr, gw, NGW, lane);
-        rowpass<true, false, true>(ap->in[0], ap->in[1], ap->out, nullptr, WSP(bf16_t, WS_H), nullptr, ap->in[4], 1.f, gw, NGW, lane);
+        convert_ffn_weights(ap->in[7], ap->in[8], ap->in[9], ln_pre, WSP(bf16_t, WS_W1), WSP(bf16_t, WS_WD), scr, gw, NGW, lane);
+        rowpass<true, false>(ap->in[0], ap->in[1], WSP(bf16_t, WS_H), nullptr, nullptr, WSP(float, WS_RSTD), nullptr, 1.f, gw, NGW, lane);
         { const float* mem_prompt = ap->in[2]; const float* mem_sample = ap->in[3]; const float* ln_mem = ap->in[6]; bf16_t* MEMN = WSP(bf16_t, WS_MEMN);
         for (int idx = gw; idx < NLAYER * NMEMTOK; idx += NGW) { const int l = idx / NMEMTOK, r = idx % NMEMTOK;
             const float* src = r < 256 ? mem_prompt + (size_t)r * D : mem_sample + (size_t)(r - 256) * D;
@@ -583,19 +572,20 @@
 #pragma unroll
             for (int j = 0; j < 8; ++j) { const f32x4 g = *(const f32x4*)(ln_mem + l * D + 256 * j + 4 * lane); const f32x4 v = x[j] * r2 * g; u32x2 w; w.x = cvt_pk_bf16(v.x, v.y); w.y = cvt_pk_bf16(v.z, v.w); ho[64 * j] = w; } } }
         { float* ropeC = WSP(float, WS_ROPE_COS); float* ropeS = WSP(float, WS_ROPE_SIN); bf16_t* csT = WSP(bf16_t, WS_CS); bf16_t* wspT = WSP(bf16_t, WS_WSP); const float* a_w_s = ap->in[13];
+        const float* gF = ln_pre + (size_t)(2 * 4 + 1) * D;
         const int gt = vcu * NTHREADS + tid, NGT = G * NTHREADS;
         for (int idx = gt; idx < 8192 * 16; idx += NGT) { const int pos = idx >> 4, j = idx & 15;
             const float invf = (float)exp(-13.122363377404328 * (double)j * 0.0625);
             const float ang = (float)pos * invf; double s, c; sincos_d((double)ang, s, c); ropeC[idx] = (float)c; ropeS[idx] = (float)s; }
-        for (int idx = gt; idx < 512 * 256; idx += NGT) { const int lp = idx >> 8, cch = idx & 255, l = lp & 255; const float fr = (float)((l * cch) & 255) * (1.0f / 256.0f);
-            csT[idx] = (bf16_t)f2bf(lp < 256 ? __builtin_amdgcn_cosf(fr) : __builtin_amdgcn_sinf(fr)); }
+        for (int idx = gt; idx < 8 * 512 * 256; idx += NGT) { const int g = idx >> 17, lp = (idx >> 8) & 511, cch = idx & 255, l = lp & 255; const float fr = (float)((l * cch) & 255) * (1.0f / 256.0f);
+            csT[idx] = (bf16_t)f2bf((lp < 256 ? __builtin_amdgcn_cosf(fr) : __builtin_amdgcn_sinf(fr)) * gF[g * 256 + cch]); }
         for (int idx = gt; idx < 2 * 8 * 128 * 128; idx += NGT) wspT[idx] = (bf16_t)f2bf(a_w_s[idx]); }
     PH_END
 
     PH_BEGIN
         pg8::BatchOrder S; S.nM = 9; S.nN = 4; S.nZ = NLAYER; S.G = G; S.c = bx; S.ldc = 1024;
         S.sAm = (size_t)256 * D; S.sAz = (size_t)NMEMTOK * D; S.sBn = (size_t)256 * D; S.sBz = (size_t)1024 * D; S.sCm = (size_t)256 * 1024; S.sCn = 256; S.sCz = (size_t)NMEMTOK * 1024;
-        pg8::EpiBf16<0> E{WSP(bf16_t, WS_KV), 1.f};
+        pg8::EpiBf16<0, 0> E{WSP(bf16_t, WS_KV), 1.f, nullptr};
         pg8::gemm_phase(tid, lds, WSP(bf16_t, WS_MEMN), WSP(bf16_t, WS_XWKV), D, D, D / 64, S, E);
     PH_END
 
@@ -603,34 +593,34 @@
         const int layer = hl >> 1, which = hl & 1;
         PH_BEGIN
             pg8::StdOrder S; S.init(NTOK, 2 * DFF, D, D, DFF, G, bx);
-            pg8::EpiSwiGLU E{WSP(bf16_t, WS_A)};
-            pg8::gemm_phase(tid, lds, WSP(bf16_t, WS_H), WSP(bf16_t, WS_W1), D, D, D / 64, S, E);
+            pg8::EpiSwiGLU E{WSP(bf16_t, WS_A), WSP(float, WS_RSTD)};
+            PREP(1) pg8::gemm_phase(tid, lds, WSP(bf16_t, WS_H), WSP(bf16_t, WS_W1), D, D, D / 64, S, E);
         PH_END
         PH_BEGIN
             pg8::StdOrder S; S.init(NTOK, D, DFF, DFF, D, G, bx);
-            pg8::EpiBf16<0> E{WSP(bf16_t, WS_H), 1.f};
-            pg8::gemm_phase(tid, lds, WSP(bf16_t, WS_A), WSP(bf16_t, WS_WD), DFF, DFF, DFF / 64, S, E);
+            pg8::EpiBf16<0, 0> E{WSP(bf16_t, WS_B), 1.f, nullptr};
+            PREP(2) pg8::gemm_phase(tid, lds, WSP(bf16_t, WS_A), WSP(bf16_t, WS_WD), DFF, DFF, DFF / 64, S, E);
         PH_END
         PH_BEGIN
-            const float* ln_pre = ap->in[4]; const float* ln_post = ap->in[5]; bf16_t* RH = WSP(bf16_t, WS_H);
+            const float* ln_pre = ap->in[4]; const float* ln_post = ap->in[5];
             const float* gpost = ln_post + (size_t)(layer * 4 + (which ? 3 : 0)) * D;
-            if (hl == 2 * NLAYER - 1) rowpass<false, true, false>(nullptr, nullptr, ap->out, RH, nullptr, gpost, nullptr, 0.5f, gw, NGW, lane);
-            else { const float* gpre = which ? ln_pre + (size_t)((layer + 1) * 4 + 0) * D : ln_pre + (size_t)(layer * 4 + 1) * D;
-                rowpass<false, true, true>(nullptr, nullptr, ap->out, RH, RH, gpost, gpre, 0.5f, gw, NGW, lane);
-                const size_t wo = (size_t)(hl + 1) * D * DFF;
-                convert_ffn_weights(ap->in[7] + wo, ap->in[8] + wo, ap->in[9] + wo, WSP(bf16_t, WS_W1), WSP(bf16_t, WS_WD), (LAS float*)(lds + wave * 16384), gw, NGW, lane); }
+            if (hl == 2 * NLAYER - 1) rowpass<false, true>(nullptr, nullptr, WSP(bf16_t, WS_H), ap->out, WSP(bf16_t, WS_B), nullptr, gpost, 0.5f, gw, NGW, lane);
+            else {
+                rowpass<false, false>(nullptr, nullptr, WSP(bf16_t, WS_H), nullptr, WSP(bf16_t, WS_B), WSP(float, WS_RSTD), gpost, 0.5f, gw, NGW, lane);
+                const size_t wo = (size_t)(hl + 1) * D * DFF; const int l2 = (hl + 1) >> 1, w2 = (hl + 1) & 1;
+                PREP(4) convert_ffn_weights(ap->in[7] + wo, ap->in[8] + wo, ap->in[9] + wo, ln_pre + (size_t)(l2 * 4 + (w2 ? 3 : 0)) * D, WSP(bf16_t, WS_W1), WSP(bf16_t, WS_WD), (LAS float*)(lds + wave * 16384), gw, NGW, lane); }
         PH_END
         if (which == 0) {
             const int kind = layer % 3, slot = layer / 3;
             if (kind == 0) {
                 PH_BEGIN
                     pg8::StdOrder S; S.init(NTOK, 4096, D, D, 4096, G, bx);
-                    pg8::EpiBf16<1> E{WSP(bf16_t, WS_A), 1.f};
-                    pg8::gemm_phase(tid, lds, WSP(bf16_t, WS_H), WSP(bf16_t, WS_AWIN) + (size_t)slot * 4096 * D, D, D, D / 64, S, E);
+                    pg8::EpiBf16<1, 1> E{WSP(bf16_t, WS_A), 1.f, WSP(float, WS_RSTD)};
+                    PREP(9) pg8::gemm_phase(tid, lds, WSP(bf16_t, WS_H), WSP(bf16_t, WS_AWIN) + (size_t)slot * 4096 * D, D, D, D / 64, S, E);
                 PH_END
                 PH_BEGIN
                     const bf16_t* RA = WSP(bf16_t, WS_A); f32x2* vstats = WSP(f32x2, WS_STATS);
-                    for (int row = gw; row < NTOK; row += NGW) {
+                    PREP(7) for (int row = gw; row < NTOK; row += NGW) {
                         const GAS u32x4* vr = (const GAS u32x4*)(RA + (size_t)row * 4096 + 2048) + lane; u32x4 v[4]; float s = 0.f;
 #pragma unroll
                         for (int j = 0; j < 4; ++j) { v[j] = vr[64 * j]; s += (bf_lo(v[j].x) + bf_hi(v[j].x)) + (bf_lo(v[j].y) + bf_hi(v[j].y)) + (bf_lo(v[j].z) + bf_hi(v[j].z)) + (bf_lo(v[j].w) + bf_hi(v[j].w)); }
@@ -645,13 +635,13 @@
                 PH_END
                 PH_BEGIN
                     using namespace att;
-                    const bf16_t* RA = WSP(bf16_t, WS_A); bf16_t* RH = WSP(bf16_t, WS_H); const f32x2* vstats = WSP(f32x2, WS_STATS); const bf16_t* wspT = WSP(bf16_t, WS_WSP);
+                    const bf16_t* RA = WSP(bf16_t, WS_A); bf16_t* MX = WSP(bf16_t, WS_B); const f32x2* vstats = WSP(f32x2, WS_STATS); const bf16_t* wspT = WSP(bf16_t, WS_WSP);
                     const float* a_b_s = ap->in[14];
                     const int r32 = lane & 31, hi2 = lane >> 5, pb = wave & 3, ch = wave >> 2;
                     const int sr = tid >> 4, sc = (tid & 15) * 8, vst0 = v_st(sr, sc), vst1 = v_st(32 + sr, sc);
                     const int vb0 = (int)(uintptr_t)(lds_raw) + v_rd_base(lane);
                     const float* lng = ap->in[11] + (size_t)slot * 2048; const float* lnb = ap->in[12] + (size_t)slot * 2048;
-                    for (int un = vcu; un < 320 * 8; un += G) {
+                    PREP(7) for (int un = vcu; un < 320 * 8; un += G) {
                         const int g = un & 7, ck = un >> 3; const int tok0 = ck * 128;
                         __syncthreads();
 #pragma unroll
@@ -683,15 +673,15 @@
 #pragma unroll
                             for (int d0 = 0; d0 < 4; ++d0) { const int c = g * 256 + ch * 128 + d0 * 32 + r32;
                                 const float uu = bf_lo((unsigned)RA[(size_t)tok * 4096 + c]);
-                                RH[(size_t)tok * D + c] = (bf16_t)f2bf(uu * (o[d0][r] + bias)); } }
+                                MX[(size_t)tok * D + c] = (bf16_t)f2bf(uu * (o[d0][r] + bias)); } }
                     }
                     __syncthreads();
                 PH_END
             } else if (kind == 1) {
                 PH_BEGIN
                     pg8::StdOrder S; S.init(NTOK, 6144, D, D, 6144, G, bx);
-                    pg8::EpiBf16<0> E{WSP(bf16_t, WS_A), 1.f};
-                    pg8::gemm_phase(tid, lds, WSP(bf16_t, WS_H), WSP(bf16_t, WS_BWQKV), D, D, D / 64, S, E);
+                    pg8::EpiBf16<0, 1> E{WSP(bf16_t, WS_A), 1.f, WSP(float, WS_RSTD)};
+                    PREP(9) pg8::gemm_phase(tid, lds, WSP(bf16_t, WS_H), WSP(bf16_t, WS_BWQKV), D, D, D / 64, S, E);
                 PH_END
                 PH_BEGIN
                     bf16_t* RA = WSP(bf16_t, WS_A); const float* ropeC = WSP(float, WS_ROPE_COS); const float* ropeS = WSP(float, WS_ROPE_SIN);
@@ -714,7 +704,7 @@
                 PH_END
                 PH_BEGIN
                     const bf16_t* RA = WSP(bf16_t, WS_A); bf16_t* RB = WSP(bf16_t, WS_B);
-                    for (int idx = vcu; idx < 5120; idx += G) {
+                    PREP(5) for (int idx = vcu; idx < 5120; idx += G) {
                         int h16, vh, qb, seq; size_t t0;
                         if (idx < 1024) { const int i = idx >> 8, w = idx & 255; const int combo = (w >> 5) * 4 + i; qb = w & 31; h16 = combo >> 1; vh = combo & 1; t0 = 0; seq = NPROMPT; }
                         else { const int id2 = idx - 1024; h16 = id2 >> 8; const int w = id2 & 255; const int b = w >> 5, jj = w & 31; vh = jj >> 4; qb = jj & 15; t0 = (size_t)NPROMPT + (size_t)b * SSAMP; seq = SSAMP; }
@@ -729,10 +719,10 @@
                     float d1 = b_lq1[lane] * b_lk1[lane] + b_lq1[lane + 64] * b_lk1[lane + 64], d2 = b_lq2[lane] * b_lk2[lane] + b_lq2[lane + 64] * b_lk2[lane + 64];
                     const float lam = expf(wave_sum(d1, lane)) - expf(wave_sum(d2, lane)) + lam_init;
                     const f32x4 sg = *(const f32x4*)(b_subln + 4 * lane); const float osc = 1.0f - lam_init;
-                    const bf16_t* O0 = WSP(bf16_t, WS_B); const bf16_t* O1 = O0 + (size_t)NTOK * D; bf16_t* RH = WSP(bf16_t, WS_H);
+                    const bf16_t* O0 = WSP(bf16_t, WS_B); const bf16_t* O1 = O0 + (size_t)NTOK * D; bf16_t* CO = WSP(bf16_t, WS_A);
                     for (int row = gw; row < NTOK; row += NGW) {
                         const GAS u32x2* p0 = (const GAS u32x2*)(O0 + (size_t)row * D) + lane; const GAS u32x2* p1 = (const GAS u32x2*)(O1 + (size_t)row * D) + lane;
-                        GAS u32x2* po = (GAS u32x2*)(RH + (size_t)row * D) + lane;
+                        GAS u32x2* po = (GAS u32x2*)(CO + (size_t)row * D) + lane;
                         u32x2 a[8], b[8];
 #pragma unroll
                         for (int j = 0; j < 8; ++j) { a[j] = p0[64 * j]; b[j] = p1[64 * j]; }
@@ -759,37 +749,40 @@
                             *(GAS u32x4*)(Ts + (size_t)k * 8192 + part * 4096 + s0) = (u32x4){w[0], w[1], w[2], w[3]}; }
                     }
                     pg8::F1Order S; S.G = G; S.c = bx;
-                    pg8::EpiBf16<0> E{WSP(bf16_t, WS_A), 1.f};
-                    pg8::gemm_phase(tid, lds, WSP(bf16_t, WS_CS), WSP(bf16_t, WS_H), 256, D, 4, S, E);
+                    pg8::EpiBf16<0, 2> E{WSP(bf16_t, WS_A), 1.f, WSP(float, WS_RSTD)};
+                    int nt4 = 4; asm volatile("" : "+s"(nt4));
+                    pg8::gemm_phase(tid, lds, WSP(bf16_t, WS_CS), WSP(bf16_t, WS_H), 256, D, nt4, S, E);
                 PH_END
                 PH_BEGIN
+                    bf16_t* Y = WSP(bf16_t, WS_A + 320 * MiB);
                     {   pg8::StdOrder S; S.init(NPROMPT, D, 16384, 16384, D, G, bx);
-                        pg8::EpiBf16<0> E{WSP(bf16_t, WS_H), 6.9053396600248786e-04f};
+                        pg8::EpiBf16<0, 0> E{Y, 6.9053396600248786e-04f, nullptr};
                         pg8::gemm_phase(tid, lds, WSP(bf16_t, WS_B), WSP(bf16_t, WS_A), 16384, 16384, 256, S, E); }
                     {   pg8::BatchOrder S; S.nM = 16; S.nN = 8; S.nZ = 8; S.G = G; S.c = bx; S.ldc = D;
                         S.sAm = (size_t)256 * 8192; S.sAz = 0; S.sBn = (size_t)256 * 8192; S.sBz = (size_t)2048 * 8192; S.sCm = (size_t)256 * D; S.sCn = 256; S.sCz = (size_t)SSAMP * D;
-                        pg8::EpiBf16<0> E{WSP(bf16_t, WS_H) + (size_t)NPROMPT * D, 9.765625e-04f};
+                        pg8::EpiBf16<0, 0> E{Y + (size_t)NPROMPT * D, 9.765625e-04f, nullptr};
                         pg8::gemm_phase(tid, lds, WSP(bf16_t, WS_B) + (size_t)8192 * 16384, WSP(bf16_t, WS_A) + (size_t)2048 * 16384, 8192, 8192, 128, S, E); }
                 PH_END
             }
             PH_BEGIN
                 const bf16_t* WOT = kind == 0 ? WSP(bf16_t, WS_AWOUT) + (size_t)slot * D * D : (kind == 1 ? WSP(bf16_t, WS_BWOUT) : WSP(bf16_t, WS_CWOUT));
+                const bf16_t* MXI = kind == 0 ? WSP(bf16_t, WS_B) : (kind == 1 ? WSP(bf16_t, WS_A) : WSP(bf16_t, WS_A + 320 * MiB));
                 pg8::StdOrder S; S.init(NTOK, D, D, D, D, G, bx);
-                pg8::EpiBf16<0> E{WSP(bf16_t, WS_A), 1.f};
-                pg8::gemm_phase(tid, lds, WSP(bf16_t, WS_H), WOT, D, D, D / 64, S, E);
+                pg8::EpiBf16<0, 0> E{kind == 1 ? WSP(bf16_t, WS_B) : WSP(bf16_t, WS_A), 1.f, nullptr};
+                PREP(9) pg8::gemm_phase(tid, lds, MXI, WOT, D, D, D / 64, S, E);
             PH_END
             PH_BEGIN
-                rowpass<false, true, true>(nullptr, nullptr, ap->out, WSP(bf16_t, WS_A), WSP(bf16_t, WS_H), ap->in[5] + (size_t)(layer * 4 + 1) * D, ap->in[4] + (size_t)(layer * 4 + 2) * D, 1.0f, gw, NGW, lane);
+                rowpass<false, false>(nullptr, nullptr, WSP(bf16_t, WS_H), nullptr, kind == 1 ? WSP(bf16_t, WS_B) : WSP(bf16_t, WS_A), WSP(float, WS_RSTD), ap->in[5] + (size_t)(layer * 4 + 1) * D, 1.0f, gw, NGW, lane);
             PH_END
             PH_BEGIN
                 pg8::StdOrder S; S.init(NTOK, 512, D, D, 512, G, bx);
-                pg8::EpiBf16<0> E{WSP(bf16_t, WS_A), 1.f};
-                pg8::gemm_phase(tid, lds, WSP(bf16_t, WS_H), WSP(bf16_t, WS_XWQ) + (size_t)layer * 512 * D, D, D, D / 64, S, E);
+                pg8::EpiBf16<0, 1> E{WSP(bf16_t, WS_A), 1.f, WSP(float, WS_RSTD)};
+                PREP(9) pg8::gemm_phase(tid, lds, WSP(bf16_t, WS_H), WSP(bf16_t, WS_XWQ) + (size_t)layer * 512 * D, D, D, D / 64, S, E);
             PH_END
             PH_BEGIN
                 const bf16_t* QX = WSP(bf16_t, WS_A); bf16_t* OX = WSP(bf16_t, WS_A) + (size_t)NTOK * 512;
                 const bf16_t* KVl = WSP(bf16_t, WS_KV) + (size_t)layer * NMEMTOK * 1024;
-                for (int idx = vcu; idx < 640; idx += G) { const int tb = idx >> 2, head = idx & 3; const int bm = tb < 32 ? 0 : 1 + ((tb - 32) >> 4);
+                PREP(8) for (int idx = vcu; idx < 640; idx += G) { const int tb = idx >> 2, head = idx & 3; const int bm = tb < 32 ? 0 : 1 + ((tb - 32) >> 4);
                     const bf16_t* Q = QX + (size_t)tb * 256 * 512 + head * 128; const bf16_t* K = KVl + (size_t)bm * 256 * 1024 + head * 128; const bf16_t* V = K + 512;
                     bf16_t* O = OX + (size_t)tb * 256 * 512 + head * 128;
                     const int tid2 = wave * 64 + lane_id_asm();
@@ -797,11 +790,11 @@
             PH_END
             PH_BEGIN
                 pg8::StdOrder S; S.init(NTOK, D, 512, 512, D, G, bx);
-                pg8::EpiBf16<0> E{WSP(bf16_t, WS_A) + (size_t)NTOK * 1024, 1.f};
-                pg8::gemm_phase(tid, lds, WSP(bf16_t, WS_A) + (size_t)NTOK * 512, WSP(bf16_t, WS_XWOUT) + (size_t)layer * D * 512, 512, 512, 8, S, E);
+                pg8::EpiBf16<0, 0> E{WSP(bf16_t, WS_A) + (size_t)NTOK * 1024, 1.f, nullptr};
+                PREP(9) pg8::gemm_phase(tid, lds, WSP(bf16_t, WS_A) + (size_t)NTOK * 512, WSP(bf16_t, WS_XWOUT) + (size_t)layer * D * 512, 512, 512, 8, S, E);
             PH_END
             PH_BEGIN
-                rowpass<false, true, true>(nullptr, nullptr, ap->out, WSP(bf16_t, WS_A) + (size_t)NTOK * 1024, WSP(bf16_t, WS_H), ap->in[5] + (size_t)(layer * 4 + 2) * D, ap->in[4] + (size_t)(layer * 4 + 3) * D, 1.0f, gw, NGW, lane);
+                rowpass<false, false>(nullptr, nullptr, WSP(bf16_t, WS_H), nullptr, WSP(bf16_t, WS_A) + (size_t)NTOK * 1024, WSP(float, WS_RSTD), ap->in[5] + (size_t)(layer * 4 + 2) * D, 1.0f, gw, NGW, lane);
             PH_END
         }
     }
```

Result: faster. 28.44 ms (-3.2%).
